# Kernel optimization log

Hardware: AMD Instinct MI355X
Metric: run time of the kernel (lower is better)

The kernel has to match this reference:

```python
"""Hybrid streaming-encoder trunk: 4 layers of a chunk-causal residual stack.

Even layers: differential attention (ALiBi, block-causal chunk mask) and RWKV-7 time mixing
run as parallel head groups behind one combined input projection and one output projection.
Odd layers: multi-scale retention in chunkwise-recurrent form.
Every layer is wrapped in a macaron pair of half-step SwiGLU FFNs, and every sub-layer uses
sandwich RMSNorm (pre-norm on the input, post-norm on the output before the residual add).

Input  x: (BATCH, SEQ, D_MODEL) float32
Output  : (BATCH, SEQ, D_MODEL)
"""
import math
import jax, jax.numpy as jnp
from jax import lax

D_MODEL = 1024
BATCH = 8
SEQ = 4096
DEPTH = 4

CHUNK = 64
Q_BLOCK = 128
D_FF = 2816
NORM_EPS = 1e-6

A_HEADS = 4
A_QK_DIM = 64
A_V_DIM = 2 * A_QK_DIM
A_WIDTH = A_HEADS * A_V_DIM
A_COLS = 3 * A_WIDTH

B_HEAD_DIM = 64
B_WIDTH = D_MODEL - A_WIDTH
B_HEADS = B_WIDTH // B_HEAD_DIM
B_DECAY_RANK = 64
B_A_RANK = 64
B_GATE_RANK = 128
B_VRES_RANK = 32
B_LN_EPS = 64e-5
B_COLS = 3 * B_WIDTH + B_DECAY_RANK + B_A_RANK + B_GATE_RANK
B_SPLITS = [B_WIDTH, 2 * B_WIDTH, 3 * B_WIDTH, 3 * B_WIDTH + B_DECAY_RANK,
            3 * B_WIDTH + B_DECAY_RANK + B_A_RANK]
EVEN_IN = A_COLS + B_COLS

C_HEADS = 4
C_QK_DIM = D_MODEL // C_HEADS
C_V_DIM = 2 * C_QK_DIM
C_QK_WIDTH = C_HEADS * C_QK_DIM
C_V_WIDTH = C_HEADS * C_V_DIM
ODD_IN = 2 * C_QK_WIDTH + 2 * C_V_WIDTH

N_EVEN = (DEPTH + 1) // 2
N_ODD = DEPTH // 2


def rms_norm(x, g, eps=NORM_EPS):
    xf = x.astype(jnp.float32)
    y = xf * lax.rsqrt(jnp.mean(xf * xf, axis=-1, keepdims=True) + eps)
    return (y * g.astype(jnp.float32)).astype(x.dtype)


def swiglu(x, w_gu, w_d):
    gate, up = jnp.split(x @ w_gu, 2, axis=-1)
    return (jax.nn.silu(gate) * up) @ w_d


def token_shift(z, mu):
    z_prev = jnp.pad(z, ((0, 0), (1, 0), (0, 0)))[:, :-1]
    return z + (z_prev - z) * mu


def diff_attention(q, k, v, lam):
    S_ = q.shape[1]
    q = q * (A_QK_DIM ** -0.5)
    slopes = 2.0 ** (-8.0 / A_HEADS * jnp.arange(1, A_HEADS + 1, dtype=jnp.float32))
    pos = jnp.arange(S_)
    chunk_id = pos // CHUNK
    outs = []
    for s0 in range(0, S_, Q_BLOCK):
        kend = s0 + Q_BLOCK
        scores = jnp.einsum('bqhmd,bkhmd->bhmqk', q[:, s0:kend], k[:, :kend]).astype(jnp.float32)
        dist = jnp.abs(pos[s0:kend][:, None] - pos[:kend][None, :]).astype(jnp.float32)
        bias = -slopes[:, None, None, None] * dist
        allowed = chunk_id[:kend][None, :] <= chunk_id[s0:kend][:, None]
        scores = jnp.where(allowed, scores + bias, -jnp.inf)
        p = jax.nn.softmax(scores, axis=-1)
        p = p[:, :, 0] - lam * p[:, :, 1]
        outs.append(jnp.einsum('bhqk,bkhe->bqhe', p.astype(v.dtype), v[:, :kend]))
    return jnp.concatenate(outs, axis=1)


def rwkv7_recurrence(r, w, k, v, kk, a):
    Bn, _, H, N = r.shape

    def step(state, inp):
        r_t, w_t, k_t, v_t, kk_t, a_t = inp
        sa = jnp.einsum('bhvk,bhk->bhv', state, -kk_t)
        state = (state * w_t[:, :, None, :]
                 + sa[..., None] * (kk_t * a_t)[:, :, None, :]
                 + v_t[..., None] * k_t[:, :, None, :])
        return state, jnp.einsum('bhvk,bhk->bhv', state, r_t)

    xs = tuple(jnp.moveaxis(t, 1, 0) for t in (r, w, k, v, kk, a))
    state0 = jnp.zeros((Bn, H, N, N), jnp.float32)
    _, y = lax.scan(step, state0, xs)
    return jnp.moveaxis(y, 0, 1)


def head_group_norm(y, w, b):
    Bn, S_ = y.shape[:2]
    mean = jnp.mean(y, axis=-1, keepdims=True)
    var = jnp.mean(jnp.square(y - mean), axis=-1, keepdims=True)
    yn = (y - mean) * lax.rsqrt(var + B_LN_EPS)
    return yn.reshape(Bn, S_, -1) * w + b


def rwkv7_time_mix(zb, mu, vec, w_up, a_up, g_up, v_first, vres):
    Bn, S_, _ = zb.shape
    f32 = jnp.float32
    zs = token_shift(zb.astype(f32), mu.astype(f32))
    r, k, v, xw, xa, xg = jnp.split(zs, B_SPLITS, axis=-1)
    w0, a0, k_k, k_a, r_k, ln_w, ln_b = vec.astype(f32)
    w = -jax.nn.softplus(-(w0 + jnp.tanh(xw) @ w_up.astype(f32))) - 0.5
    decay = jnp.exp(-jnp.exp(w))
    if vres is not None:
        v0, v_down, v_up = vres
        v = v + (v_first - v) * jax.nn.sigmoid(v0.astype(f32) + (v @ v_down.astype(f32)) @ v_up.astype(f32))
    a = jax.nn.sigmoid(a0 + xa @ a_up.astype(f32))
    g = jax.nn.sigmoid(xg) @ g_up.astype(f32)
    heads = lambda t: t.reshape(Bn, S_, B_HEADS, B_HEAD_DIM)
    kk = heads(k * k_k)
    kk = kk / jnp.maximum(jnp.sqrt(jnp.sum(kk * kk, axis=-1, keepdims=True)), 1e-12)
    k = k * (1.0 + (a - 1.0) * k_a)
    rh, kh, vh = heads(r), heads(k), heads(v)
    y = rwkv7_recurrence(rh, heads(decay), kh, vh, kk, heads(a))
    y = head_group_norm(y, ln_w, ln_b)
    r_k_h = r_k.reshape(B_HEADS, B_HEAD_DIM)
    bonus = jnp.sum(rh * kh * r_k_h, axis=-1, keepdims=True) * vh
    y = y + bonus.reshape(Bn, S_, B_WIDTH)
    return y * g, v


def diff_rwkv_mixer(h, w_in, w_out, lam_vecs, subln, lam_init, mu, vec, w_up, a_up, g_up, v_first, vres):
    Bn, S_, _ = h.shape
    z = h @ w_in
    za, zb = z[..., :A_COLS], z[..., A_COLS:]
    qa, ka, va = jnp.split(za, 3, axis=-1)
    qa = qa.reshape(Bn, S_, A_HEADS, 2, A_QK_DIM)
    ka = ka.reshape(Bn, S_, A_HEADS, 2, A_QK_DIM)
    va = va.reshape(Bn, S_, A_HEADS, A_V_DIM)
    lv = lam_vecs.astype(jnp.float32)
    lam = jnp.exp(jnp.sum(lv[0] * lv[1])) - jnp.exp(jnp.sum(lv[2] * lv[3])) + lam_init
    oa = diff_attention(qa, ka, va, lam)
    oa = rms_norm(oa, subln) * (1.0 - lam_init)
    ob, v_b = rwkv7_time_mix(zb, mu, vec, w_up, a_up, g_up, v_first, vres)
    mix = jnp.concatenate([oa.reshape(Bn, S_, A_WIDTH), ob.astype(h.dtype)], axis=-1)
    return mix @ w_out, v_b


def retention(q, k, v):
    Bn, S_, H, _ = q.shape
    dk, dv = q.shape[-1], v.shape[-1]
    n_chunks = S_ // CHUNK
    log_g = jnp.log(1.0 - 2.0 ** (-5.0 - jnp.arange(H, dtype=jnp.float32)))
    idx = jnp.arange(CHUNK, dtype=jnp.float32)
    intra = jnp.exp(log_g[:, None, None] * jnp.abs(idx[:, None] - idx[None, :]))
    q_decay = jnp.exp(log_g[:, None] * (idx + 1.0))
    k_decay = jnp.exp(log_g[:, None] * (CHUNK - 1.0 - idx))
    chunk_decay = jnp.exp(log_g * CHUNK)

    def to_chunks(t):
        return t.reshape(Bn, n_chunks, CHUNK, H, t.shape[-1]).transpose(1, 0, 3, 2, 4)

    def step(state, inp):
        qc, kc, vc = inp
        scores = jnp.einsum('bhid,bhjd->bhij', qc, kc) * intra
        y = (jnp.einsum('bhij,bhjv->bhiv', scores, vc)
             + jnp.einsum('bhid,bhdv->bhiv', qc, state) * q_decay[:, :, None])
        state = (state * chunk_decay[:, None, None]
                 + jnp.einsum('bhjd,bhjv->bhdv', kc * k_decay[:, :, None], vc))
        return state, y

    state0 = jnp.zeros((Bn, H, dk, dv), jnp.float32)
    _, y = lax.scan(step, state0, (to_chunks(q), to_chunks(k), to_chunks(v)))
    return y.transpose(1, 0, 3, 2, 4).reshape(Bn, S_, H, dv)


def retention_mixer(h, w_in, w_out):
    Bn, S_, _ = h.shape
    z = (h @ w_in).astype(jnp.float32)
    q, k, v, g = jnp.split(z, [C_QK_WIDTH, 2 * C_QK_WIDTH, 2 * C_QK_WIDTH + C_V_WIDTH], axis=-1)
    q = q.reshape(Bn, S_, C_HEADS, C_QK_DIM)
    k = k.reshape(Bn, S_, C_HEADS, C_QK_DIM) * (C_QK_DIM ** -0.5)
    v = v.reshape(Bn, S_, C_HEADS, C_V_DIM)
    y = retention(q, k, v)
    y = y * lax.rsqrt(jnp.mean(y * y, axis=-1, keepdims=True) + NORM_EPS)
    y = jax.nn.silu(g) * y.reshape(Bn, S_, C_V_WIDTH)
    return y.astype(h.dtype) @ w_out


def setup_inputs(seed: int = 0) -> dict:
    key = jax.random.key(seed)
    ks = jax.random.split(key, 24)
    nrm = lambda k, shape, s: s * jax.random.normal(k, shape, jnp.float32)
    x = nrm(ks[0], (BATCH, SEQ, D_MODEL), 1.0)
    norms = 1.0 + nrm(ks[1], (DEPTH, 6, D_MODEL), 0.05)
    ffn_wgu = nrm(ks[2], (DEPTH, 2, D_MODEL, 2 * D_FF), D_MODEL ** -0.5)
    ffn_wd = nrm(ks[3], (DEPTH, 2, D_FF, D_MODEL), D_FF ** -0.5)
    even_w_in = nrm(ks[4], (N_EVEN, D_MODEL, EVEN_IN), D_MODEL ** -0.5)
    even_w_out = nrm(ks[5], (N_EVEN, D_MODEL, D_MODEL), D_MODEL ** -0.5)
    diff_lam = nrm(ks[6], (N_EVEN, 4, A_QK_DIM), 0.1)
    diff_subln = 1.0 + nrm(ks[7], (N_EVEN, A_V_DIM), 0.05)
    rwkv_mu = jax.random.uniform(ks[8], (N_EVEN, B_COLS), jnp.float32)
    vshape = (N_EVEN, B_WIDTH)
    w0 = jnp.linspace(-6.0, -1.0, B_WIDTH, dtype=jnp.float32)[None, :] + nrm(ks[9], vshape, 0.1)
    a0 = nrm(ks[10], vshape, 0.1)
    k_k = 0.85 + nrm(ks[11], vshape, 0.05)
    k_a = 1.0 + nrm(ks[12], vshape, 0.05)
    r_k = nrm(ks[13], vshape, 0.1)
    ln_w = 1.0 + nrm(ks[14], vshape, 0.05)
    ln_b = nrm(ks[15], vshape, 0.02)
    rwkv_vec = jnp.stack([w0, a0, k_k, k_a, r_k, ln_w, ln_b], axis=1)
    rwkv_w_up = nrm(ks[16], (N_EVEN, B_DECAY_RANK, B_WIDTH), 0.1 * B_DECAY_RANK ** -0.5)
    rwkv_a_up = nrm(ks[17], (N_EVEN, B_A_RANK, B_WIDTH), 0.5 * B_A_RANK ** -0.5)
    rwkv_g_up = nrm(ks[18], (N_EVEN, B_GATE_RANK, B_WIDTH), B_GATE_RANK ** -0.5)
    rwkv_v0 = nrm(ks[19], (N_EVEN - 1, B_WIDTH), 0.1)
    rwkv_v_down = nrm(ks[20], (N_EVEN - 1, B_WIDTH, B_VRES_RANK), B_WIDTH ** -0.5)
    rwkv_v_up = nrm(ks[21], (N_EVEN - 1, B_VRES_RANK, B_WIDTH), 0.5 * B_VRES_RANK ** -0.5)
    odd_w_in = nrm(ks[22], (N_ODD, D_MODEL, ODD_IN), D_MODEL ** -0.5)
    odd_w_out = nrm(ks[23], (N_ODD, C_V_WIDTH, D_MODEL), C_V_WIDTH ** -0.5)
    return {'x': x, 'norms': norms, 'ffn_wgu': ffn_wgu, 'ffn_wd': ffn_wd,
            'even_w_in': even_w_in, 'even_w_out': even_w_out,
            'diff_lam': diff_lam, 'diff_subln': diff_subln,
            'rwkv_mu': rwkv_mu, 'rwkv_vec': rwkv_vec,
            'rwkv_w_up': rwkv_w_up, 'rwkv_a_up': rwkv_a_up, 'rwkv_g_up': rwkv_g_up,
            'rwkv_v0': rwkv_v0, 'rwkv_v_down': rwkv_v_down, 'rwkv_v_up': rwkv_v_up,
            'odd_w_in': odd_w_in, 'odd_w_out': odd_w_out}


def reference(x, norms, ffn_wgu, ffn_wd, even_w_in, even_w_out, diff_lam, diff_subln,
              rwkv_mu, rwkv_vec, rwkv_w_up, rwkv_a_up, rwkv_g_up,
              rwkv_v0, rwkv_v_down, rwkv_v_up, odd_w_in, odd_w_out):
    v_first = None
    for i in range(DEPTH):
        g = norms[i]
        x = x + 0.5 * rms_norm(swiglu(rms_norm(x, g[0]), ffn_wgu[i, 0], ffn_wd[i, 0]), g[1])
        h = rms_norm(x, g[2])
        j = i // 2
        if i % 2 == 0:
            lam_init = 0.8 - 0.6 * math.exp(-0.3 * i)
            vres = None if j == 0 else (rwkv_v0[j - 1], rwkv_v_down[j - 1], rwkv_v_up[j - 1])
            mix, v_b = diff_rwkv_mixer(h, even_w_in[j], even_w_out[j], diff_lam[j], diff_subln[j],
                                       lam_init, rwkv_mu[j], rwkv_vec[j], rwkv_w_up[j],
                                       rwkv_a_up[j], rwkv_g_up[j], v_first, vres)
            if j == 0:
                v_first = v_b
        else:
            mix = retention_mixer(h, odd_w_in[j], odd_w_out[j])
        x = x + rms_norm(mix, g[3])
        x = x + 0.5 * rms_norm(swiglu(rms_norm(x, g[4]), ffn_wgu[i, 1], ffn_wd[i, 1]), g[5])
    return x
```

## Files before the change

### kernel.hip

```cpp
#include <hip/hip_runtime.h>
#include <hip/hip_cooperative_groups.h>
#include <cstdio>
#include <cstdint>
namespace cg = cooperative_groups;

#define LAS __attribute__((address_space(3)))
#define DI __device__ __forceinline__
typedef unsigned short bf16_t;
typedef short bf16x8 __attribute__((ext_vector_type(8)));
typedef short s16x4 __attribute__((ext_vector_type(4)));
typedef float f32x4 __attribute__((ext_vector_type(4)));
typedef float f32x2 __attribute__((ext_vector_type(2)));
typedef unsigned u32x4 __attribute__((ext_vector_type(4)));
typedef unsigned u32x2 __attribute__((ext_vector_type(2)));
typedef __bf16 bf16x2_t __attribute__((ext_vector_type(2)));

#ifndef DUP_MASK
#define DUP_MASK 0
#endif
#ifndef MK_PER_PHASE
#define MK_PER_PHASE 0
#endif

constexpr int M_TOK = 32768, SEQ = 4096, DM = 1024, DFF = 2816, NWAVES = 8, NTHR = 512;
constexpr int EVEN_IN = 3328, ODD_IN = 6144;
constexpr float NORM_EPS = 1e-6f;
constexpr float LOG2E = 1.4426950408889634f;

constexpr size_t MiB = 1u << 20;
constexpr size_t WS_CTL = 0, CTL_BYTES = 65536;
constexpr size_t WS_RINV = 1 * MiB;
constexpr size_t WS_WGU0 = 2 * MiB, WS_WD0 = 13 * MiB, WS_WIN = 19 * MiB, WS_WOUT = 31 * MiB, WS_WGU1 = 35 * MiB, WS_WD1 = 46 * MiB;
constexpr size_t WS_LORA = 51 * MiB + 512 * 1024;
constexpr size_t WS_VFIRST = 52 * MiB;
constexpr size_t WS_TMP = 84 * MiB;
constexpr size_t WS_XB = WS_TMP, WS_F = WS_TMP + 64 * MiB;
constexpr size_t WS_BIG = 212 * MiB;
constexpr size_t WS_H = WS_BIG, WS_ZODD = WS_BIG, WS_MIXE = WS_BIG + 112 * MiB, WS_ZEVEN = WS_BIG + 176 * MiB;
constexpr size_t WS_RW = WS_TMP;
constexpr size_t RW_STRIDE = (size_t)M_TOK * 512;
constexpr size_t WS_YB = WS_TMP;
constexpr size_t WS_END = 596 * MiB;

constexpr int LDS_MAIN = 131072, LDS_BYTES = LDS_MAIN + 256;

DI float bf2f(unsigned short b) { return __uint_as_float((unsigned)b << 16); }
DI unsigned cvtpk(float lo, float hi) { f32x2 v = {lo, hi}; bf16x2_t b = __builtin_convertvector(v, bf16x2_t); return __builtin_bit_cast(unsigned, b); }
DI bf16_t f2bf(float f) { return (bf16_t)(cvtpk(f, 0.f) & 0xffffu); }
DI float wave_sum(float v) {
#pragma unroll
  for (int o = 1; o < 64; o <<= 1) v += __shfl_xor(v, o);
  return v;
}
DI float sigmoidf_(float x) { return __builtin_amdgcn_rcpf(1.f + __builtin_amdgcn_exp2f(-x * LOG2E)); }
DI float siluf_(float x) { return x * sigmoidf_(x); }
DI float tanhf_(float x) { return 2.f * sigmoidf_(2.f * x) - 1.f; }
DI void unpack8(const bf16x8 v, float (&f)[8]) {
#pragma unroll
  for (int e = 0; e < 8; ++e) f[e] = bf2f((unsigned short)v[e]);
}
#define MFMA16(a, b, c) __builtin_amdgcn_mfma_f32_16x16x32_bf16((a), (b), (c), 0, 0, 0)
typedef short v4i16_t __attribute__((ext_vector_type(4)));
DI s16x4 tr_read(const LAS unsigned char* p) { return __builtin_bit_cast(s16x4, __builtin_amdgcn_ds_read_tr16_b64_v4i16((LAS v4i16_t*)p)); }
DI bf16x8 comb8(s16x4 lo, s16x4 hi) { return __builtin_shufflevector(lo, hi, 0, 1, 2, 3, 4, 5, 6, 7); }
template <int CTRL> DI float dppf(float v) { return __builtin_bit_cast(float, __builtin_amdgcn_update_dpp(0, __builtin_bit_cast(int, v), CTRL, 0xF, 0xF, true)); }
DI float row16_sum(float v) {
  v += dppf<0xB1>(v); v += dppf<0x4E>(v); v += dppf<0x141>(v); v += dppf<0x140>(v); return v;
}

namespace pg8 {
constexpr int BM = 256, BK = 64, HALF = 128, HTB = HALF * BK * 2, STAGE_BYTES = 8 * HTB, NXCD = 8, WGM = 8;
__host__ __device__ __forceinline__ int lds_byte(int r, int c) { const int st = (r >> 4) * 2 + (c >> 5), rr = r & 15, cc = c & 31, ob = rr * 64 + cc * 2; return st * 1024 + (ob ^ (((ob >> 9) & 1) << 5)); }
__host__ __device__ __forceinline__ void stage_rc(int b, int& R, int& C) { const int st = b / 1024, sb = b % 1024, swz = sb ^ (((sb >> 9) & 1) << 5); R = (st >> 1) * 16 + swz / 64; C = (st & 1) * 32 + (swz % 64) / 2; }
__host__ __device__ __forceinline__ int perm32(int rho) { const int n = rho >> 4, i = rho & 15; return 8 * (i >> 2) + 4 * n + (i & 3); }
struct Unit { int pm, pn; };
struct Gemm { const bf16_t* A; const bf16_t* Bt; int M, N, K, lda, ldb; };
struct StaticOrder {
  int nM, nN, nwg, G, c;
  __device__ void init(int M, int N, int G_, int c_) { nM = M / BM; nN = N / BM; nwg = nM * nN; G = G_; c = c_; }
  __device__ bool next(int i, Unit& u) const {
    const long L = (long)i * G + c; if (L >= nwg) return false;
    int wgid = (int)L; { const int q = nwg / NXCD, r = nwg % NXCD, xcd = wgid % NXCD, off = wgid / NXCD; wgid = (xcd < r ? xcd * (q + 1) : r * (q + 1) + (xcd - r) * q) + off; }
    const int nig = WGM * nN, gid = wgid / nig, fm = gid * WGM, gsz = (nM - fm) < WGM ? (nM - fm) : WGM;
    u.pm = fm + ((wgid % nig) % gsz); u.pn = (wgid % nig) / gsz; return true;
  }
};
template <int MODE> struct Epi {
  static constexpr bool PERM = true;
  bf16_t* O; int ldc; const float* rs;
  DI void operator()(const f32x4 (&acc)[2][2][4][2], const Unit& u, int wr, int wc, int fr, int fq) const {
    const int row0 = u.pm * BM + wr * 64 + fr;
    if constexpr (MODE == 2) {
      const int col0 = u.pn * HALF + wc * 32 + 8 * fq;
#pragma unroll
      for (int ai = 0; ai < 2; ++ai)
#pragma unroll
        for (int m = 0; m < 4; ++m) {
          const int row = row0 + ai * HALF + m * 16; const float r = rs[row];
          f32x4 g0 = acc[ai][0][m][0] * r, g1 = acc[ai][0][m][1] * r, u0 = acc[ai][1][m][0] * r, u1 = acc[ai][1][m][1] * r;
          float h[8];
#pragma unroll
          for (int e = 0; e < 4; ++e) { h[e] = siluf_(g0[e]) * u0[e]; h[4 + e] = siluf_(g1[e]) * u1[e]; }
          u32x4 w; w.x = cvtpk(h[0], h[1]); w.y = cvtpk(h[2], h[3]); w.z = cvtpk(h[4], h[5]); w.w = cvtpk(h[6], h[7]);
          *(u32x4*)(O + (size_t)row * ldc + col0) = w;
        }
    } else {
      const int col0 = u.pn * BM + wc * 32 + 8 * fq;
#pragma unroll
      for (int ai = 0; ai < 2; ++ai)
#pragma unroll
        for (int m = 0; m < 4; ++m) {
          const int row = row0 + ai * HALF + m * 16; float r = 1.f; if constexpr (MODE == 1) r = rs[row];
          bf16_t* rowp = O + (size_t)row * ldc + col0;
#pragma unroll
          for (int bj = 0; bj < 2; ++bj) { f32x4 v0 = acc[ai][bj][m][0] * r, v1 = acc[ai][bj][m][1] * r;
            u32x4 w; w.x = cvtpk(v0[0], v0[1]); w.y = cvtpk(v0[2], v0[3]); w.z = cvtpk(v1[0], v1[1]); w.w = cvtpk(v1[2], v1[3]);
            *(u32x4*)(rowp + bj * HALF) = w; }
        }
    }
  }
};

struct EpiRT {
  static constexpr bool PERM = true;
  int mode; bf16_t* O; int ldc; const float* rs;
  DI void operator()(const f32x4 (&acc)[2][2][4][2], const Unit& u, int wr, int wc, int fr, int fq) const {
    if (mode == 2) { Epi<2> e{O, ldc, rs}; e(acc, u, wr, wc, fr, fq); }
    else if (mode == 1) { Epi<1> e{O, ldc, rs}; e(acc, u, wr, wc, fr, fq); }
    else { Epi<0> e{O, ldc, rs}; e(acc, u, wr, wc, fr, fq); }
  }
};

template <class EpiT>
DI void gemm_phase(LAS unsigned char* lds, const Gemm g, const StaticOrder& S, const EpiT& E) {
  const int tid = threadIdx.x, wid = __builtin_amdgcn_readfirstlane(tid >> 6), lane = tid & 63, wr = wid >> 2, wc = wid & 3, fr = lane & 15, fq = lane >> 4;
  const int K = g.K, nt = K / BK;
  unsigned voffA[2], voffB[2];
#pragma unroll
  for (int i = 0; i < 2; ++i) { int R, C; stage_rc(tid * 16 + i * 8192, R, C); const int Rb = EpiT::PERM ? ((R & ~31) + perm32(R & 31)) : R;
    voffA[i] = (unsigned)(R * g.lda + C) * 2u; voffB[i] = (unsigned)(Rb * g.ldb + C) * 2u; }
  const size_t kstep = (size_t)(BK * 2);
  const size_t hstepA = (size_t)HALF * g.lda * 2, hstepB = (size_t)HALF * g.ldb * 2;
  const size_t tstepA = 2 * hstepA, tstepB = 2 * hstepB;
  const unsigned ldsw = (unsigned)wid * 1024u;
  const int aoff = lds_byte(wr * 64 + fr, fq * 8), boff = lds_byte(wc * 32 + fr, fq * 8);
#define PG8_SA(b, h) (((b) * 2 + (h)) * HTB)
#define PG8_SB(b, h) ((4 + (b) * 2 + (h)) * HTB)
#define PG8_STAGE(bufoff, gbase, voff) do { _Pragma("unroll") for (int _i = 0; _i < 2; ++_i) \
    __builtin_amdgcn_global_load_lds((const unsigned*)((const char*)(gbase) + (voff)[_i]), (LAS unsigned*)(lds + (bufoff) + ldsw + _i * 8192), 16, 0, 0); } while (0)
#define PG8_LDA(dst, b, h) do { _Pragma("unroll") for (int m = 0; m < 4; ++m) _Pragma("unroll") for (int k = 0; k < 2; ++k) dst[m][k] = *(const LAS bf16x8*)(lds + PG8_SA(b, h) + aoff + m * 2048 + k * 1024); } while (0)
#define PG8_LDB(dst, b, h) do { _Pragma("unroll") for (int n = 0; n < 2; ++n) _Pragma("unroll") for (int k = 0; k < 2; ++k) dst[n][k] = *(const LAS bf16x8*)(lds + PG8_SB(b, h) + boff + n * 2048 + k * 1024); } while (0)
#define PG8_MMA(ai, bj, At, Bt) do { __builtin_amdgcn_s_setprio(1); _Pragma("unroll") for (int m = 0; m < 4; ++m) _Pragma("unroll") for (int n = 0; n < 2; ++n) _Pragma("unroll") for (int k = 0; k < 2; ++k) \
    acc[ai][bj][m][n] = __builtin_amdgcn_mfma_f32_16x16x32_bf16(Bt[n][k], At[m][k], acc[ai][bj][m][n], 0, 0, 0); __builtin_amdgcn_s_setprio(0); } while (0)
#define PG8_WAIT_V(n) asm volatile("s_waitcnt vmcnt(" #n ")" ::: "memory")
#define PG8_WAIT_L(n) asm volatile("s_waitcnt lgkmcnt(" #n ")" ::: "memory")
#define PG8_BAR __builtin_amdgcn_s_barrier()
#define PG8_SCHED __builtin_amdgcn_sched_barrier(0)
  Unit cur, nxt; int ui = 0;
  if (!S.next(0, cur)) return;
  f32x4 acc[2][2][4][2];
#pragma unroll
  for (int a = 0; a < 2; ++a)
#pragma unroll
    for (int b = 0; b < 2; ++b)
#pragma unroll
      for (int m = 0; m < 4; ++m)
#pragma unroll
        for (int n = 0; n < 2; ++n) acc[a][b][m][n] = (f32x4){0.f, 0.f, 0.f, 0.f};
  bf16x8 At[4][2], B0[2][2], B1[2][2];
  const char* cA = (const char*)g.A + (size_t)cur.pm * tstepA; const char* cB = (const char*)g.Bt + (size_t)cur.pn * tstepB;
  PG8_STAGE(PG8_SB(0, 0), cB, voffB); PG8_STAGE(PG8_SB(0, 1), cB + hstepB, voffB); PG8_STAGE(PG8_SA(0, 0), cA, voffA); PG8_STAGE(PG8_SA(0, 1), cA + hstepA, voffA);
  if (wr == 1) PG8_BAR;
  PG8_WAIT_V(2); PG8_BAR;
  PG8_STAGE(PG8_SB(1, 0), cB + kstep, voffB); PG8_STAGE(PG8_SA(1, 0), cA + kstep, voffA); PG8_STAGE(PG8_SB(1, 1), cB + hstepB + kstep, voffB);
  PG8_WAIT_V(6); PG8_BAR;
  for (;;) {
    const bool has_next = S.next(ui + 1, nxt);
    const char* nA = has_next ? (const char*)g.A + (size_t)nxt.pm * tstepA : cA; const char* nB = has_next ? (const char*)g.Bt + (size_t)nxt.pn * tstepB : cB;
    for (int t = 0; t < nt; t += 2) {
      const bool last = (t == nt - 2);
      const char* a1 = cA + (size_t)(t + 1) * kstep;
      const char* a2 = last ? nA : cA + (size_t)(t + 2) * kstep; const char* b2 = last ? nB : cB + (size_t)(t + 2) * kstep;
      const char* a3 = a2 + kstep; const char* b3 = b2 + kstep;
      PG8_LDB(B0, 0, 0); PG8_LDB(B1, 0, 1); PG8_SCHED; PG8_LDA(At, 0, 0); PG8_STAGE(PG8_SA(1, 1), a1 + hstepA, voffA);
      PG8_WAIT_V(8); PG8_WAIT_L(0); PG8_BAR; PG8_MMA(0, 0, At, B0); PG8_MMA(0, 1, At, B1); PG8_BAR; PG8_SCHED;
      PG8_LDA(At, 0, 1); PG8_STAGE(PG8_SB(0, 0), b2, voffB); PG8_STAGE(PG8_SB(0, 1), b2 + hstepB, voffB); PG8_STAGE(PG8_SA(0, 0), a2, voffA);
      PG8_WAIT_V(8); PG8_WAIT_L(0); PG8_BAR; PG8_MMA(1, 0, At, B0); PG8_MMA(1, 1, At, B1); PG8_BAR; PG8_SCHED;
      PG8_LDB(B0, 1, 0); PG8_LDB(B1, 1, 1); PG8_SCHED; PG8_LDA(At, 1, 0); PG8_STAGE(PG8_SA(0, 1), a2 + hstepA, voffA);
      PG8_WAIT_V(8); PG8_WAIT_L(0); PG8_BAR; PG8_MMA(0, 0, At, B0); PG8_MMA(0, 1, At, B1); PG8_BAR; PG8_SCHED;
      PG8_LDA(At, 1, 1); PG8_STAGE(PG8_SB(1, 0), b3, voffB); PG8_STAGE(PG8_SB(1, 1), b3 + hstepB, voffB); PG8_STAGE(PG8_SA(1, 0), a3, voffA);
      PG8_WAIT_V(8); PG8_WAIT_L(0); PG8_BAR; PG8_MMA(1, 0, At, B0); PG8_MMA(1, 1, At, B1); PG8_BAR; PG8_SCHED;
    }
    if (wr == 0) PG8_BAR;
    E(acc, cur, wr, wc, fr, fq);
    if (!has_next) break;
#pragma unroll
    for (int a = 0; a < 2; ++a)
#pragma unroll
      for (int b = 0; b < 2; ++b)
#pragma unroll
        for (int m = 0; m < 4; ++m)
#pragma unroll
          for (int n = 0; n < 2; ++n) acc[a][b][m][n] = (f32x4){0.f, 0.f, 0.f, 0.f};
    cur = nxt; cA = nA; cB = nB; ++ui;
    if (wr == 1) PG8_BAR;
  }
  PG8_WAIT_V(0);
  PG8_BAR;
#undef PG8_SA
#undef PG8_SB
#undef PG8_STAGE
#undef PG8_LDA
#undef PG8_LDB
#undef PG8_MMA
#undef PG8_WAIT_V
#undef PG8_WAIT_L
#undef PG8_BAR
#undef PG8_SCHED
}
}

struct Args { const float* in[18]; float* out; unsigned char* ws; int ph_lo, ph_hi; };
struct Ctx {
  LAS unsigned char* lds;
  int tid, lane, wave, G, bid, z;
  unsigned char* ws; float* out;
};
enum { IN_X = 0, IN_NORMS, IN_WGU, IN_WD, IN_EWIN, IN_EWOUT, IN_LAM, IN_SUBLN, IN_MU, IN_VEC, IN_WUP, IN_AUP, IN_GUP, IN_V0, IN_VDOWN, IN_VUP, IN_OWIN, IN_OWOUT };

DI void transpose_item(const float* W, int K, int N, bf16_t* WT, int mode, const float* gain, int sc_lo, int sc_hi, float sc, LAS float* scr, int item, int lane) {
  const int nblk = N / 32, kb = item / nblk, nb = item % nblk, k0 = 64 * kb, n0 = 32 * nb;
  const float cs = (n0 >= sc_lo && n0 < sc_hi) ? sc : 1.f;
#pragma unroll 8
  for (int i = 0; i < 32; ++i) { const int kk = 2 * i + (lane >> 5); const float gk = gain ? gain[k0 + kk] * cs : cs;
    scr[kk * 33 + (lane & 31)] = W[(size_t)(k0 + kk) * N + n0 + (lane & 31)] * gk; }
  asm volatile("s_waitcnt lgkmcnt(0)" ::: "memory");
  int d0 = n0;
  if (mode == 1) d0 = (n0 < DFF) ? 256 * (n0 / 128) + (n0 % 128) : 256 * ((n0 - DFF) / 128) + 128 + ((n0 - DFF) % 128);
  const int c = lane & 7;
#pragma unroll
  for (int j = 0; j < 4; ++j) { const int n = (lane >> 3) + 8 * j; const LAS float* s = scr + (8 * c) * 33 + n;
    u32x4 o; o.x = cvtpk(s[0 * 33], s[1 * 33]); o.y = cvtpk(s[2 * 33], s[3 * 33]); o.z = cvtpk(s[4 * 33], s[5 * 33]); o.w = cvtpk(s[6 * 33], s[7 * 33]);
    *(u32x4*)(WT + (size_t)(d0 + n) * K + k0 + 8 * c) = o; }
  asm volatile("s_waitcnt lgkmcnt(0)" ::: "memory");
}

DI void convert_layer(const Ctx& c, const Args& a, int L) {
  LAS float* scr = (LAS float*)(c.lds + c.wave * 16384);
  const int gw = c.bid * NWAVES + c.wave, NGW = c.G * NWAVES;
  const bool even = (L & 1) == 0; const int j = L >> 1;
  const float* norms = a.in[c.z + IN_NORMS] + (size_t)L * 6 * DM;
  const float* wgu0 = a.in[c.z + IN_WGU] + (size_t)(L * 2 + 0) * DM * 2 * DFF; const float* wgu1 = a.in[c.z + IN_WGU] + (size_t)(L * 2 + 1) * DM * 2 * DFF;
  const float* wd0 = a.in[c.z + IN_WD] + (size_t)(L * 2 + 0) * DFF * DM; const float* wd1 = a.in[c.z + IN_WD] + (size_t)(L * 2 + 1) * DFF * DM;
  const float* win = even ? a.in[c.z + IN_EWIN] + (size_t)j * DM * EVEN_IN : a.in[c.z + IN_OWIN] + (size_t)j * DM * ODD_IN;
  const float* wout = even ? a.in[c.z + IN_EWOUT] + (size_t)j * DM * DM : a.in[c.z + IN_OWOUT] + (size_t)j * 2048 * DM;
  const int NIN = even ? EVEN_IN : ODD_IN, KOUT = even ? DM : 2048;
  const int I_GU = (DM / 64) * (2 * DFF / 32), I_D = (DFF / 64) * (DM / 32), I_IN = (DM / 64) * (NIN / 32), I_OUT = (KOUT / 64) * (DM / 32);
  const int NIT = 2 * I_GU + 2 * I_D + I_IN + I_OUT;
  bf16_t* WGU0 = (bf16_t*)(c.ws + WS_WGU0); bf16_t* WGU1 = (bf16_t*)(c.ws + WS_WGU1); bf16_t* WD0 = (bf16_t*)(c.ws + WS_WD0); bf16_t* WD1 = (bf16_t*)(c.ws + WS_WD1);
  bf16_t* WIN = (bf16_t*)(c.ws + WS_WIN); bf16_t* WOUT = (bf16_t*)(c.ws + WS_WOUT);
  if (even) {
    bf16_t* WUPT = (bf16_t*)(c.ws + WS_LORA); bf16_t* AUPT = WUPT + 512 * 64; bf16_t* GUPT = AUPT + 512 * 64; bf16_t* VDT = GUPT + 512 * 128; bf16_t* VUPT = VDT + 32 * 512;
    const float* w_up = a.in[c.z + IN_WUP] + (size_t)j * 64 * 512; const float* a_up = a.in[c.z + IN_AUP] + (size_t)j * 64 * 512; const float* g_up = a.in[c.z + IN_GUP] + (size_t)j * 128 * 512;
    const int NS = 16 + 16 + 32 + (j > 0 ? 8 : 0);
    for (int it = gw; it < NS; it += NGW) {
      int r = it;
      if (r < 16) { transpose_item(w_up, 64, 512, WUPT, 0, nullptr, 0, 0, 1.f, scr, r, c.lane); continue; } r -= 16;
      if (r < 16) { transpose_item(a_up, 64, 512, AUPT, 0, nullptr, 0, 0, 1.f, scr, r, c.lane); continue; } r -= 16;
      if (r < 32) { transpose_item(g_up, 128, 512, GUPT, 0, nullptr, 0, 0, 1.f, scr, r, c.lane); continue; } r -= 32;
      transpose_item(a.in[c.z + IN_VDOWN] + (size_t)(j - 1) * 512 * 32, 512, 32, VDT, 0, nullptr, 0, 0, 1.f, scr, r, c.lane);
    }
    if (j > 0) { const float* v_up = a.in[c.z + IN_VUP] + (size_t)(j - 1) * 32 * 512;
      for (int e = c.bid * NTHR + c.tid; e < 32 * 512; e += c.G * NTHR) { const int n = e >> 5, k = e & 31; VUPT[e] = f2bf(v_up[(size_t)k * 512 + n]); } }
  }
  for (int it = gw; it < NIT; it += NGW) {
    int r = it;
    if (r < I_GU) { transpose_item(wgu0, DM, 2 * DFF, WGU0, 1, norms + 0 * DM, 0, 0, 1.f, scr, r, c.lane); continue; } r -= I_GU;
    if (r < I_GU) { transpose_item(wgu1, DM, 2 * DFF, WGU1, 1, norms + 4 * DM, 0, 0, 1.f, scr, r, c.lane); continue; } r -= I_GU;
    if (r < I_D) { transpose_item(wd0, DFF, DM, WD0, 0, nullptr, 0, 0, 1.f, scr, r, c.lane); continue; } r -= I_D;
    if (r < I_D) { transpose_item(wd1, DFF, DM, WD1, 0, nullptr, 0, 0, 1.f, scr, r, c.lane); continue; } r -= I_D;
    if (r < I_IN) { transpose_item(win, DM, NIN, WIN, 0, norms + 2 * DM, even ? 0 : 1024, even ? 0 : 2048, 0.0625f, scr, r, c.lane); continue; } r -= I_IN;
    transpose_item(wout, KOUT, DM, WOUT, 0, nullptr, 0, 0, 1.f, scr, r, c.lane);
  }
}

DI void rowpass(const Ctx& c, const float* xin, const bf16_t* F, const float* gain, float coef) {
  const int gw = c.bid * NWAVES + c.wave, NGW = c.G * NWAVES;
  bf16_t* XB = (bf16_t*)(c.ws + WS_XB); float* RINV = (float*)(c.ws + WS_RINV);
  f32x4 gv[4];
  if (F) {
#pragma unroll
    for (int j = 0; j < 4; ++j) gv[j] = *(const f32x4*)(gain + 256 * j + 4 * c.lane);
  }
  for (int row = gw; row < M_TOK; row += NGW) {
    const f32x4* xr = (const f32x4*)(xin + (size_t)row * DM) + c.lane;
    f32x4 v[4];
#pragma unroll
    for (int j = 0; j < 4; ++j) v[j] = xr[64 * j];
    if (F) {
      const u32x2* fr = (const u32x2*)(F + (size_t)row * DM) + c.lane;
      f32x4 f[4]; float ss = 0.f;
#pragma unroll
      for (int j = 0; j < 4; ++j) { const u32x2 w = fr[64 * j];
        f[j] = (f32x4){__uint_as_float(w.x << 16), __uint_as_float(w.x & 0xffff0000u), __uint_as_float(w.y << 16), __uint_as_float(w.y & 0xffff0000u)};
        ss += (f[j].x * f[j].x + f[j].y * f[j].y) + (f[j].z * f[j].z + f[j].w * f[j].w); }
      const float r = coef * __builtin_amdgcn_rsqf(wave_sum(ss) * (1.f / DM) + NORM_EPS);
#pragma unroll
      for (int j = 0; j < 4; ++j) v[j] = v[j] + f[j] * gv[j] * r;
    }
    float s2 = 0.f;
#pragma unroll
    for (int j = 0; j < 4; ++j) s2 += (v[j].x * v[j].x + v[j].y * v[j].y) + (v[j].z * v[j].z + v[j].w * v[j].w);
    s2 = wave_sum(s2);
    f32x4* xo = (f32x4*)(c.out + (size_t)row * DM) + c.lane;
    u32x2* xb = (u32x2*)(XB + (size_t)row * DM) + c.lane;
#pragma unroll
    for (int j = 0; j < 4; ++j) { xo[64 * j] = v[j]; u32x2 w; w.x = cvtpk(v[j].x, v[j].y); w.y = cvtpk(v[j].z, v[j].w); xb[64 * j] = w; }
    if (c.lane == 0) RINV[row] = __builtin_amdgcn_rsqf(s2 * (1.f / DM) + NORM_EPS);
  }
}

DI f32x4 ld_bf4(const bf16_t* p) { const u32x2 w = *(const u32x2*)p; return (f32x4){__uint_as_float(w.x << 16), __uint_as_float(w.x & 0xffff0000u), __uint_as_float(w.y << 16), __uint_as_float(w.y & 0xffff0000u)}; }
DI void st_bf4(bf16_t* p, f32x4 v) { u32x2 w; w.x = cvtpk(v.x, v.y); w.y = cvtpk(v.z, v.w); *(u32x2*)p = w; }
DI void rwkv_prep(const Ctx& c, const Args& a, int j) {
  const bf16_t* Z = (const bf16_t*)(c.ws + WS_ZEVEN);
  bf16_t* RW = (bf16_t*)(c.ws + WS_RW);
  bf16_t* VF = (bf16_t*)(c.ws + WS_VFIRST);
  const bf16_t* WUPT = (const bf16_t*)(c.ws + WS_LORA); const bf16_t* AUPT = WUPT + 512 * 64; const bf16_t* GUPT = AUPT + 512 * 64;
  const bf16_t* VDT = GUPT + 512 * 128; const bf16_t* VUPT = VDT + 32 * 512;
  const float* mu = a.in[c.z + IN_MU] + (size_t)j * 1792;
  const float* vec = a.in[c.z + IN_VEC] + (size_t)j * 7 * 512;
  const bool vres = j > 0;
  const float* v0p = a.in[c.z + IN_V0] + (size_t)(j > 0 ? j - 1 : 0) * 512;
  constexpr int XS = 528, VS = 1040, US = 80;
  LAS unsigned char* xsb = c.lds; LAS unsigned char* vsb = c.lds + 16896; LAS unsigned char* ub = c.lds + 50176;
  const int tid = c.tid, lane = c.lane, w = c.wave, l15 = lane & 15, quad = lane >> 4;
  for (int u = c.bid; u < M_TOK / 32; u += c.G) {
    const int t0 = u * 32; const bool first = (t0 % SEQ) == 0;
    __syncthreads();
    {
      const int cc = tid & 255, tg = tid >> 8; const float m = mu[1536 + cc];
      const int tb = t0 + tg * 16;
      float prev = (first && tg == 0) ? 0.f : bf2f(Z[(size_t)(tb - 1) * EVEN_IN + 3072 + cc]);
#pragma unroll 4
      for (int i = 0; i < 16; ++i) { const float cur = bf2f(Z[(size_t)(tb + i) * EVEN_IN + 3072 + cc]); const float zs = cur + (prev - cur) * m; prev = cur;
        const float val = cc < 64 ? tanhf_(zs) : (cc < 128 ? zs : sigmoidf_(zs)); *(LAS bf16_t*)(xsb + (tg * 16 + i) * XS + cc * 2) = f2bf(val); }
    }
    __syncthreads();
#pragma unroll 1
    for (int tt = 0; tt < 2; ++tt) {
      const int t = t0 + 16 * tt + l15; const bool tfirst = (t % SEQ) == 0;
      const LAS unsigned char* xr = xsb + (16 * tt + l15) * XS + quad * 16;
      float ss = 0.f;
#pragma unroll 2
      for (int ct = 0; ct < 4; ++ct) {
        const int col = 64 * w + 16 * ct + 4 * quad;
        const size_t wr = (size_t)(64 * w + 16 * ct + l15);
        f32x4 x = {0.f, 0.f, 0.f, 0.f}, z = x;
#pragma unroll
        for (int ks = 0; ks < 2; ++ks) x = MFMA16(*(const bf16x8*)(WUPT + wr * 64 + 32 * ks + 8 * quad), *(const LAS bf16x8*)(xr + ks * 64), x);
#pragma unroll
        for (int ks = 0; ks < 4; ++ks) z = MFMA16(*(const bf16x8*)(GUPT + wr * 128 + 32 * ks + 8 * quad), *(const LAS bf16x8*)(xr + 256 + ks * 64), z);
        const bf16_t* zp = Z + (size_t)t * EVEN_IN + 1536 + col;
        const f32x4 cr = ld_bf4(zp), ck = ld_bf4(zp + 512), cv = ld_bf4(zp + 1024);
        f32x4 pr = {0.f, 0.f, 0.f, 0.f}, pk = pr, pv = pr;
        if (!tfirst) { pr = ld_bf4(zp - EVEN_IN); pk = ld_bf4(zp - EVEN_IN + 512); pv = ld_bf4(zp - EVEN_IN + 1024); }
        const f32x4 mr = *(const f32x4*)(mu + col), mk = *(const f32x4*)(mu + 512 + col), mv = *(const f32x4*)(mu + 1024 + col);
        const f32x4 w0 = *(const f32x4*)(vec + col), k_k = *(const f32x4*)(vec + 1024 + col);
        const f32x4 rr = cr + (pr - cr) * mr, k1 = ck + (pk - ck) * mk, vv = cv + (pv - cv) * mv;
        f32x4 ew;
#pragma unroll
        for (int e = 0; e < 4; ++e) ew[e] = 0.60653065971f * sigmoidf_(w0[e] + x[e]);
        const f32x4 kkr = k1 * k_k; ss += (kkr.x * kkr.x + kkr.y * kkr.y) + (kkr.z * kkr.z + kkr.w * kkr.w);
        const size_t o = (size_t)t * 512 + col;
        st_bf4(RW + 0 * RW_STRIDE + o, ew); st_bf4(RW + 4 * RW_STRIDE + o, rr); st_bf4(RW + 6 * RW_STRIDE + o, z);
        if (!vres) { st_bf4(RW + 5 * RW_STRIDE + o, vv); st_bf4(VF + o, vv); }
        else { u32x2 wv; wv.x = cvtpk(vv.x, vv.y); wv.y = cvtpk(vv.z, vv.w); *(LAS u32x2*)(vsb + (16 * tt + l15) * VS + col * 2) = wv; }
      }
      ss += __shfl_xor(ss, 16); ss += __shfl_xor(ss, 32);
      const float rinv = 1.f / fmaxf(sqrtf(ss), 1e-12f);
#pragma unroll 2
      for (int ct = 0; ct < 4; ++ct) {
        const int col = 64 * w + 16 * ct + 4 * quad;
        const size_t wr = (size_t)(64 * w + 16 * ct + l15);
        f32x4 y = {0.f, 0.f, 0.f, 0.f};
#pragma unroll
        for (int ks = 0; ks < 2; ++ks) y = MFMA16(*(const bf16x8*)(AUPT + wr * 64 + 32 * ks + 8 * quad), *(const LAS bf16x8*)(xr + 128 + ks * 64), y);
        const bf16_t* zp = Z + (size_t)t * EVEN_IN + 1536 + 512 + col;
        const f32x4 ck = ld_bf4(zp); f32x4 pk = {0.f, 0.f, 0.f, 0.f};
        if (!tfirst) pk = ld_bf4(zp - EVEN_IN);
        const f32x4 mk = *(const f32x4*)(mu + 512 + col), a0 = *(const f32x4*)(vec + 512 + col);
        const f32x4 k_k = *(const f32x4*)(vec + 1024 + col), k_a = *(const f32x4*)(vec + 1536 + col);
        const f32x4 k1 = ck + (pk - ck) * mk;
        f32x4 a1;
#pragma unroll
        for (int e = 0; e < 4; ++e) a1[e] = sigmoidf_(a0[e] + y[e]);
        const f32x4 kk = k1 * k_k * rinv;
        const f32x4 kmod = k1 * (1.f + (a1 - 1.f) * k_a);
        const size_t o = (size_t)t * 512 + col;
        st_bf4(RW + 1 * RW_STRIDE + o, kk); st_bf4(RW + 2 * RW_STRIDE + o, kk * a1); st_bf4(RW + 3 * RW_STRIDE + o, kmod);
      }
    }
    if (vres) {
      __syncthreads();
      if (w < 4) { const int mt = w >> 1, tt = w & 1; f32x4 acc = {0.f, 0.f, 0.f, 0.f};
#pragma unroll 4
        for (int ks = 0; ks < 16; ++ks) acc = MFMA16(*(const bf16x8*)(VDT + (size_t)(16 * mt + l15) * 512 + 32 * ks + 8 * quad), *(const LAS bf16x8*)(vsb + (16 * tt + l15) * VS + (32 * ks + 8 * quad) * 2), acc);
        u32x2 wv; wv.x = cvtpk(acc.x, acc.y); wv.y = cvtpk(acc.z, acc.w); *(LAS u32x2*)(ub + (16 * tt + l15) * US + (16 * mt + 4 * quad) * 2) = wv; }
      __syncthreads();
#pragma unroll 2
      for (int ct = 0; ct < 4; ++ct) {
        const int col = 64 * w + 16 * ct + 4 * quad;
        const bf16x8 fu = *(const bf16x8*)(VUPT + (size_t)(64 * w + 16 * ct + l15) * 32 + 8 * quad);
        const f32x4 v0 = *(const f32x4*)(v0p + col);
#pragma unroll
        for (int tt = 0; tt < 2; ++tt) {
          f32x4 sacc = {0.f, 0.f, 0.f, 0.f};
          sacc = MFMA16(fu, *(const LAS bf16x8*)(ub + (16 * tt + l15) * US + quad * 16), sacc);
          const size_t o = (size_t)(t0 + 16 * tt + l15) * 512 + col;
          const u32x2 wv = *(const LAS u32x2*)(vsb + (16 * tt + l15) * VS + col * 2);
          const f32x4 vv = {__uint_as_float(wv.x << 16), __uint_as_float(wv.x & 0xffff0000u), __uint_as_float(wv.y << 16), __uint_as_float(wv.y & 0xffff0000u)};
          const f32x4 vf = ld_bf4(VF + o); f32x4 r;
#pragma unroll
          for (int e = 0; e < 4; ++e) r[e] = vv[e] + (vf[e] - vv[e]) * sigmoidf_(v0[e] + sacc[e]);
          st_bf4(RW + 5 * RW_STRIDE + o, r);
        }
      }
    }
  }
}

DI void rwkv_scan_item(const Ctx& c, int item) {
  const int bh = item >> 2, qtr = item & 3, b = bh >> 3, h = bh & 7;
  const bf16_t* RW = (const bf16_t*)(c.ws + WS_RW);
  bf16_t* MIX = (bf16_t*)(c.ws + WS_MIXE);
  const int tid = c.tid, lane = c.lane, rg = lane >> 4, c4 = lane & 15, row = (c.wave & 3) * 4 + rg;
  constexpr int BUF_F = 32 * 320 + 32 * 16;
  LAS float* buf0 = (LAS float*)c.lds;
  LAS float* ybuf = (LAS float*)c.lds + 2 * BUF_F;
  const size_t tokbase = (size_t)b * SEQ;
  const int i2 = tid & 255;
  const int l_step = i2 >> 3, l_c8 = i2 & 7, l_arr = tid >> 8;
  const bf16_t* src01 = RW + (size_t)l_arr * RW_STRIDE + (tokbase + l_step) * 512 + h * 64 + l_c8 * 8;
  const int vid = tid - 256;
  const bf16_t* srcv = RW + 5 * RW_STRIDE + (tokbase + ((vid >> 1) & 31)) * 512 + h * 64 + qtr * 16 + (vid & 1) * 8;
  bf16x8 p0, p1, p2;
  auto issue = [&](int ch) {
    const size_t off = (size_t)ch * 32 * 512;
    p0 = *(const bf16x8*)(src01 + off); p1 = *(const bf16x8*)(src01 + 2 * RW_STRIDE + off);
    if (tid < 256) p2 = *(const bf16x8*)(src01 + 4 * RW_STRIDE + off);
    else if (tid < 320) p2 = *(const bf16x8*)(srcv + off);
  };
  auto stash = [&](int bsel) {
    LAS float* B = buf0 + bsel * BUF_F;
    float f[8];
    { unpack8(p0, f); LAS float* d = B + l_step * 320 + l_arr * 64 + l_c8 * 8;
      if (l_arr == 0) {
#pragma unroll
        for (int e = 0; e < 8; ++e) f[e] = __builtin_amdgcn_exp2f(-f[e] * LOG2E);
      } else {
#pragma unroll
        for (int e = 0; e < 8; ++e) f[e] = -f[e];
      }
      *(LAS f32x4*)d = (f32x4){f[0], f[1], f[2], f[3]}; *(LAS f32x4*)(d + 4) = (f32x4){f[4], f[5], f[6], f[7]}; }
    { unpack8(p1, f); LAS float* d = B + l_step * 320 + (l_arr + 2) * 64 + l_c8 * 8;
      *(LAS f32x4*)d = (f32x4){f[0], f[1], f[2], f[3]}; *(LAS f32x4*)(d + 4) = (f32x4){f[4], f[5], f[6], f[7]}; }
    if (tid < 256) { unpack8(p2, f); LAS float* d = B + l_step * 320 + 4 * 64 + l_c8 * 8;
      *(LAS f32x4*)d = (f32x4){f[0], f[1], f[2], f[3]}; *(LAS f32x4*)(d + 4) = (f32x4){f[4], f[5], f[6], f[7]}; }
    else if (tid < 320) { unpack8(p2, f); LAS float* d = B + 32 * 320 + (vid >> 1) * 16 + (vid & 1) * 8;
      *(LAS f32x4*)d = (f32x4){f[0], f[1], f[2], f[3]}; *(LAS f32x4*)(d + 4) = (f32x4){f[4], f[5], f[6], f[7]}; }
  };
  __syncthreads();
  issue(0); stash(0);
  if (1 < SEQ / 32) issue(1);
  __syncthreads();
  f32x2 S0 = {0.f, 0.f}, S1 = {0.f, 0.f};
#pragma unroll 1
  for (int ch = 0; ch < SEQ / 32; ++ch) {
    if (ch + 1 < SEQ / 32) stash((ch + 1) & 1);
    if (ch + 2 < SEQ / 32) issue(ch + 2);
    LAS float* yb = ybuf + (ch & 1) * 512;
    if (c.wave < 4) {
      const LAS float* B = buf0 + (ch & 1) * BUF_F;
      const LAS float* Lb = B + c4 * 4; const LAS float* Vb = B + 32 * 320 + row;
      float yk0 = 0.f, yk1 = 0.f;
      f32x4 dw = *(const LAS f32x4*)(Lb), nk = *(const LAS f32x4*)(Lb + 64), ka = *(const LAS f32x4*)(Lb + 128), kv = *(const LAS f32x4*)(Lb + 192), rv = *(const LAS f32x4*)(Lb + 256);
      float vv = Vb[0];
#pragma unroll
      for (int s = 0; s < 32; ++s) {
        f32x4 dwn = dw, nkn = nk, kan = ka, kvn = kv, rvn = rv; float vvn = vv;
        if (s + 1 < 32) { const LAS float* L = Lb + (s + 1) * 320;
          dwn = *(const LAS f32x4*)(L); nkn = *(const LAS f32x4*)(L + 64); kan = *(const LAS f32x4*)(L + 128); kvn = *(const LAS f32x4*)(L + 192); rvn = *(const LAS f32x4*)(L + 256);
          vvn = Vb[(s + 1) * 16]; }
        __builtin_amdgcn_sched_barrier(0);
        f32x2 t = S0 * (f32x2){nk.x, nk.y}; t = S1 * (f32x2){nk.z, nk.w} + t;
        const float sa = row16_sum(t.x + t.y);
        const f32x2 tk0 = (f32x2){kv.x, kv.y} * vv, tk1 = (f32x2){kv.z, kv.w} * vv;
        S0 = S0 * (f32x2){dw.x, dw.y} + tk0; S1 = S1 * (f32x2){dw.z, dw.w} + tk1;
        S0 = (f32x2){ka.x, ka.y} * sa + S0; S1 = (f32x2){ka.z, ka.w} * sa + S1;
        f32x2 u = S0 * (f32x2){rv.x, rv.y}; u = S1 * (f32x2){rv.z, rv.w} + u;
        const float y = row16_sum(u.x + u.y);
        if (s < 16) yk0 = (c4 == s) ? y : yk0; else yk1 = (c4 == s - 16) ? y : yk1;
        __builtin_amdgcn_sched_barrier(0);
        dw = dwn; nk = nkn; ka = kan; kv = kvn; rv = rvn; vv = vvn;
      }
      yb[c4 * 16 + row] = yk0; yb[(16 + c4) * 16 + row] = yk1;
    }
    __syncthreads();
    if (tid < 256) { const int s = tid >> 3, r2 = (tid & 7) * 2; const float y0 = yb[s * 16 + r2], y1 = yb[s * 16 + r2 + 1];
      *(unsigned*)(MIX + (tokbase + ch * 32 + s) * 1024 + 512 + h * 64 + qtr * 16 + r2) = cvtpk(y0, y1); }
  }
}

DI void attn_unit(const Ctx& c, const Args& a, int j, int b, int h, int c2, float lam, float lam_init) {
  const bf16_t* Z = (const bf16_t*)(c.ws + WS_ZEVEN) + (size_t)b * SEQ * EVEN_IN;
  bf16_t* MIX = (bf16_t*)(c.ws + WS_MIXE) + (size_t)b * SEQ * 1024;
  const float* subln = a.in[c.z + IN_SUBLN] + (size_t)j * 128;
  const int tid = c.tid, lane = c.lane, wave = c.wave, l15 = lane & 15, quad = lane >> 4, q_ = l15 >> 2, p_ = l15 & 3;
  const int q0 = 128 * c2 + 16 * wave, my_chunk = 2 * c2 + (wave >> 2), nkt = 2 * c2 + 2;
  constexpr int RS = 272, IMG = 64 * RS, BUFB = 2 * IMG;
  bf16x8 qf[2][2];
#pragma unroll
  for (int m = 0; m < 2; ++m)
#pragma unroll
    for (int ks = 0; ks < 2; ++ks) qf[m][ks] = *(const bf16x8*)(Z + (size_t)(q0 + l15) * EVEN_IN + h * 128 + m * 64 + ks * 32 + quad * 8);
  f32x4 o[2][8];
#pragma unroll
  for (int m = 0; m < 2; ++m)
#pragma unroll
    for (int d = 0; d < 8; ++d) o[m][d] = (f32x4){0.f, 0.f, 0.f, 0.f};
  float mrun[2] = {-1e30f, -1e30f}, lrun[2] = {0.f, 0.f};
  const float slope2 = __builtin_amdgcn_exp2f(-2.f * (float)(h + 1)) * LOG2E, sc2 = 0.125f * LOG2E;
  u32x4 pf[4];
  const int prow = tid >> 4, pc16 = tid & 15;
  const bf16_t* ksrc = Z + (size_t)prow * EVEN_IN + 512 + h * 128 + pc16 * 8;
  auto issue = [&](int kt) {
    const bf16_t* s = ksrc + (size_t)kt * 64 * EVEN_IN;
    pf[0] = *(const u32x4*)(s); pf[1] = *(const u32x4*)(s + (size_t)32 * EVEN_IN);
    pf[2] = *(const u32x4*)(s + 512); pf[3] = *(const u32x4*)(s + (size_t)32 * EVEN_IN + 512);
  };
  auto stash = [&](int bsel) {
    LAS unsigned char* B = c.lds + bsel * BUFB + prow * RS + pc16 * 16;
    *(LAS u32x4*)(B) = pf[0]; *(LAS u32x4*)(B + 32 * RS) = pf[1]; *(LAS u32x4*)(B + IMG) = pf[2]; *(LAS u32x4*)(B + IMG + 32 * RS) = pf[3];
  };
  issue(0); stash(0);
  __syncthreads();
#pragma unroll 1
  for (int kt = 0; kt < nkt; ++kt) {
    const bool has_next = kt + 1 < nkt;
    if (has_next) issue(kt + 1);
    if (kt <= my_chunk) {
      const LAS unsigned char* Kb = c.lds + (kt & 1) * BUFB; const LAS unsigned char* Vb = Kb + IMG;
      f32x4 s[2][4];
#pragma unroll
      for (int m = 0; m < 2; ++m)
#pragma unroll
        for (int t16 = 0; t16 < 4; ++t16) { f32x4 acc = {0.f, 0.f, 0.f, 0.f};
#pragma unroll
          for (int ks = 0; ks < 2; ++ks) { const bf16x8 kf = *(const LAS bf16x8*)(Kb + (16 * t16 + l15) * RS + (m * 64 + ks * 32 + quad * 8) * 2); acc = MFMA16(kf, qf[m][ks], acc); }
          s[m][t16] = acc; }
      const float dbase = (float)(q0 + l15 - 64 * kt - 4 * quad);
      bf16x8 pfr[2][2];
#pragma unroll
      for (int m = 0; m < 2; ++m) {
        float mx = -1e30f;
#pragma unroll
        for (int t16 = 0; t16 < 4; ++t16)
#pragma unroll
          for (int e = 0; e < 4; ++e) { const float d = __builtin_fabsf(dbase - (float)(16 * t16 + e)); const float v = s[m][t16][e] * sc2 - slope2 * d; s[m][t16][e] = v; mx = fmaxf(mx, v); }
        mx = fmaxf(mx, __shfl_xor(mx, 16)); mx = fmaxf(mx, __shfl_xor(mx, 32));
        const float mnew = fmaxf(mrun[m], mx), alpha = __builtin_amdgcn_exp2f(mrun[m] - mnew); mrun[m] = mnew;
        float ps = 0.f;
#pragma unroll
        for (int t16 = 0; t16 < 4; ++t16)
#pragma unroll
          for (int e = 0; e < 4; ++e) { const float p = __builtin_amdgcn_exp2f(s[m][t16][e] - mnew); s[m][t16][e] = p; ps += p; }
        lrun[m] = lrun[m] * alpha + ps;
#pragma unroll
        for (int d = 0; d < 8; ++d) o[m][d] = o[m][d] * alpha;
#pragma unroll
        for (int s2 = 0; s2 < 2; ++s2) { u32x4 w; w.x = cvtpk(s[m][2 * s2][0], s[m][2 * s2][1]); w.y = cvtpk(s[m][2 * s2][2], s[m][2 * s2][3]);
          w.z = cvtpk(s[m][2 * s2 + 1][0], s[m][2 * s2 + 1][1]); w.w = cvtpk(s[m][2 * s2 + 1][2], s[m][2 * s2 + 1][3]); pfr[m][s2] = __builtin_bit_cast(bf16x8, w); }
      }
#pragma unroll
      for (int s2 = 0; s2 < 2; ++s2)
#pragma unroll
        for (int d = 0; d < 8; ++d) {
          const LAS unsigned char* vp = Vb + (32 * s2 + 4 * quad + q_) * RS + (16 * d + 4 * p_) * 2;
          const bf16x8 vf = comb8(tr_read(vp), tr_read(vp + 16 * RS));
          o[0][d] = MFMA16(vf, pfr[0][s2], o[0][d]); o[1][d] = MFMA16(vf, pfr[1][s2], o[1][d]);
        }
    }
    if (has_next) stash((kt + 1) & 1);
    __syncthreads();
  }
  float inv[2];
#pragma unroll
  for (int m = 0; m < 2; ++m) { float l = lrun[m]; l += __shfl_xor(l, 16); l += __shfl_xor(l, 32); inv[m] = 1.f / l; }
  const float i1 = lam * inv[1];
  float ss = 0.f;
#pragma unroll
  for (int d = 0; d < 8; ++d)
#pragma unroll
    for (int e = 0; e < 4; ++e) { const float v = o[0][d][e] * inv[0] - o[1][d][e] * i1; o[0][d][e] = v; ss += v * v; }
  ss += __shfl_xor(ss, 16); ss += __shfl_xor(ss, 32);
  const float rn = __builtin_amdgcn_rsqf(ss * (1.f / 128.f) + NORM_EPS) * (1.f - lam_init);
  bf16_t* orow = MIX + (size_t)(q0 + l15) * 1024 + h * 128 + 4 * quad;
#pragma unroll
  for (int d = 0; d < 8; ++d) { const f32x4 g = *(const f32x4*)(subln + 16 * d + 4 * quad);
    u32x2 w; w.x = cvtpk(o[0][d][0] * rn * g.x, o[0][d][1] * rn * g.y); w.y = cvtpk(o[0][d][2] * rn * g.z, o[0][d][3] * rn * g.w);
    *(u32x2*)(orow + 16 * d) = w; }
}

DI void attn_phase(const Ctx& c, const Args& a, int j, int layer, unsigned* counter) {
  const float* lv = a.in[c.z + IN_LAM] + (size_t)j * 4 * 64;
  const float lam_init = 0.8f - 0.6f * __expf(-0.3f * (float)layer);
  const float d1 = wave_sum(lv[c.lane] * lv[64 + c.lane]), d2 = wave_sum(lv[128 + c.lane] * lv[192 + c.lane]);
  const float lam = __expf(d1) - __expf(d2) + lam_init;
  LAS int* qw = (LAS int*)(c.lds + LDS_MAIN + 64);
  const int x = c.bid & 7;
  unsigned* cnt = counter + x;
  for (;;) {
    __syncthreads();
    if (c.tid == 0) *qw = (int)atomicAdd(cnt, 1u);
    __syncthreads();
    const int item = *qw;
    if (item >= 128) break;
    const int c2 = 31 - (item & 31), bh = x * 4 + (item >> 5);
    attn_unit(c, a, j, bh >> 2, bh & 3, c2, lam, lam_init);
  }
}

DI void rwkv_post(const Ctx& c, const Args& a, int j) {
  const bf16_t* RW = (const bf16_t*)(c.ws + WS_RW);
  bf16_t* MIX = (bf16_t*)(c.ws + WS_MIXE);
  const float* vec = a.in[c.z + IN_VEC] + (size_t)j * 7 * 512;
  const int gw = c.bid * NWAVES + c.wave, NGW = c.G * NWAVES;
  for (int p = gw; p < M_TOK * 8; p += NGW) {
    const int t = p >> 3, h = p & 7, cc = h * 64 + c.lane; const size_t o = (size_t)t * 512 + cc;
    const float y = bf2f(MIX[(size_t)t * 1024 + 512 + cc]);
    const float r = bf2f(RW[4 * RW_STRIDE + o]), k = bf2f(RW[3 * RW_STRIDE + o]), v = bf2f(RW[5 * RW_STRIDE + o]), g = bf2f(RW[6 * RW_STRIDE + o]);
    const float mean = wave_sum(y) * (1.f / 64.f), d = y - mean, var = wave_sum(d * d) * (1.f / 64.f);
    const float yn = d * __builtin_amdgcn_rsqf(var + 64e-5f) * vec[5 * 512 + cc] + vec[6 * 512 + cc];
    const float bonus = wave_sum(r * k * vec[4 * 512 + cc]) * v;
    MIX[(size_t)t * 1024 + 512 + cc] = f2bf((yn + bonus) * g);
  }
}

DI void retention_unit(const Ctx& c, int bh, int slice) {
  const int b = bh >> 2, h = bh & 3;
  const bf16_t* Z = (const bf16_t*)(c.ws + WS_ZODD) + (size_t)b * SEQ * ODD_IN;
  bf16_t* YB = (bf16_t*)(c.ws + WS_YB) + (size_t)b * SEQ * 2048 + h * 512 + slice * 64;
  const int tid = c.tid, lane = c.lane, wave = c.wave, l15 = lane & 15, quad = lane >> 4, q_ = l15 >> 2, p_ = l15 & 3;
  constexpr int RQ = 528, RV = 144;
  LAS unsigned char* Qi = c.lds; LAS unsigned char* Ki = c.lds + 33792; LAS unsigned char* Vi = c.lds + 67584; LAS unsigned char* Vdi = c.lds + 76800;
  LAS unsigned char* Sci = c.lds + 86016; LAS unsigned char* Si = c.lds + 95232;
  const float log2g = __log2f(1.f - __builtin_amdgcn_exp2f(-5.f - (float)h));
  const float cd = __builtin_amdgcn_exp2f(log2g * 64.f);
  f32x4 st[2][4];
#pragma unroll
  for (int mt = 0; mt < 2; ++mt)
#pragma unroll
    for (int nt = 0; nt < 4; ++nt) st[mt][nt] = (f32x4){0.f, 0.f, 0.f, 0.f};
  u32x4 pq[4], pk[4], pv;
  const int prow = tid >> 5, pc = tid & 31;
  const bf16_t* qsrc = Z + (size_t)prow * ODD_IN + h * 256 + pc * 8;
  const int vrow = tid >> 3, vc = tid & 7;
  const bf16_t* vsrc = Z + (size_t)vrow * ODD_IN + 2048 + h * 512 + slice * 64 + vc * 8;
  auto issue = [&](int ch) {
    const size_t off = (size_t)ch * 64 * ODD_IN;
#pragma unroll
    for (int i = 0; i < 4; ++i) { pq[i] = *(const u32x4*)(qsrc + off + (size_t)(16 * i) * ODD_IN); pk[i] = *(const u32x4*)(qsrc + off + (size_t)(16 * i) * ODD_IN + 1024); }
    pv = *(const u32x4*)(vsrc + off);
  };
  auto stash = [&]() {
#pragma unroll
    for (int i = 0; i < 4; ++i) { *(LAS u32x4*)(Qi + (prow + 16 * i) * RQ + pc * 16) = pq[i]; *(LAS u32x4*)(Ki + (prow + 16 * i) * RQ + pc * 16) = pk[i]; }
    *(LAS u32x4*)(Vi + vrow * RV + vc * 16) = pv;
  };
  __syncthreads();
  issue(0);
  for (int i = tid; i < 33792 / 16; i += NTHR) *(LAS u32x4*)(Si + i * 16) = (u32x4){0u, 0u, 0u, 0u};
  stash();
  __syncthreads();
#pragma unroll 1
  for (int ch = 0; ch < 64; ++ch) {
    if (ch + 1 < 64) issue(ch + 1);
    {
      const int it = wave >> 1;
#pragma unroll
      for (int jj2 = 0; jj2 < 2; ++jj2) { const int jt = 2 * (wave & 1) + jj2; f32x4 acc = {0.f, 0.f, 0.f, 0.f};
#pragma unroll
        for (int ks = 0; ks < 8; ++ks) { const bf16x8 kf = *(const LAS bf16x8*)(Ki + (16 * jt + l15) * RQ + (32 * ks + 8 * quad) * 2);
          const bf16x8 qf = *(const LAS bf16x8*)(Qi + (16 * it + l15) * RQ + (32 * ks + 8 * quad) * 2); acc = MFMA16(kf, qf, acc); }
        const int i = 16 * it + l15, j0 = 16 * jt + 4 * quad; float v[4];
#pragma unroll
        for (int e = 0; e < 4; ++e) v[e] = acc[e] * __builtin_amdgcn_exp2f(log2g * __builtin_fabsf((float)(i - j0 - e)));
        u32x2 w; w.x = cvtpk(v[0], v[1]); w.y = cvtpk(v[2], v[3]); *(LAS u32x2*)(Sci + i * RV + j0 * 2) = w; }
      { const bf16x8 v8 = *(const LAS bf16x8*)(Vi + vrow * RV + vc * 16); float f[8]; unpack8(v8, f); const float kd = __builtin_amdgcn_exp2f(log2g * (float)(63 - vrow));
        u32x4 w; w.x = cvtpk(f[0] * kd, f[1] * kd); w.y = cvtpk(f[2] * kd, f[3] * kd); w.z = cvtpk(f[4] * kd, f[5] * kd); w.w = cvtpk(f[6] * kd, f[7] * kd);
        *(LAS u32x4*)(Vdi + vrow * RV + vc * 16) = w; }
    }
    __syncthreads();
    {
      const int et = wave >> 1;
#pragma unroll
      for (int ii = 0; ii < 2; ++ii) { const int it2 = 2 * (wave & 1) + ii; f32x4 acc = {0.f, 0.f, 0.f, 0.f};
#pragma unroll
        for (int ks = 0; ks < 8; ++ks) { const bf16x8 sf = *(const LAS bf16x8*)(Si + (16 * et + l15) * RQ + (32 * ks + 8 * quad) * 2);
          const bf16x8 qf = *(const LAS bf16x8*)(Qi + (16 * it2 + l15) * RQ + (32 * ks + 8 * quad) * 2); acc = MFMA16(sf, qf, acc); }
        const float qd = __builtin_amdgcn_exp2f(log2g * (float)(16 * it2 + l15 + 1)); acc = acc * qd;
#pragma unroll
        for (int s = 0; s < 2; ++s) { const LAS unsigned char* vp = Vi + (32 * s + 8 * quad + q_) * RV + (16 * et + 4 * p_) * 2;
          const bf16x8 vf = comb8(tr_read(vp), tr_read(vp + 4 * RV));
          const bf16x8 sc = *(const LAS bf16x8*)(Sci + (16 * it2 + l15) * RV + (32 * s + 8 * quad) * 2); acc = MFMA16(vf, sc, acc); }
        u32x2 w; w.x = cvtpk(acc[0], acc[1]); w.y = cvtpk(acc[2], acc[3]);
        *(u32x2*)(YB + (size_t)(ch * 64 + 16 * it2 + l15) * 2048 + 16 * et + 4 * quad) = w; }
#pragma unroll
      for (int mt = 0; mt < 2; ++mt)
#pragma unroll
        for (int nt = 0; nt < 4; ++nt) st[mt][nt] = st[mt][nt] * cd;
#pragma unroll
      for (int s = 0; s < 2; ++s) { bf16x8 vd[4];
#pragma unroll
        for (int nt = 0; nt < 4; ++nt) { const LAS unsigned char* vp = Vdi + (32 * s + 8 * quad + q_) * RV + (16 * nt + 4 * p_) * 2; vd[nt] = comb8(tr_read(vp), tr_read(vp + 4 * RV)); }
#pragma unroll
        for (int mt = 0; mt < 2; ++mt) { const LAS unsigned char* kp = Ki + (32 * s + 8 * quad + q_) * RQ + (32 * wave + 16 * mt + 4 * p_) * 2;
          const bf16x8 kf = comb8(tr_read(kp), tr_read(kp + 4 * RQ));
#pragma unroll
          for (int nt = 0; nt < 4; ++nt) st[mt][nt] = MFMA16(kf, vd[nt], st[mt][nt]); } }
    }
    __syncthreads();
#pragma unroll
    for (int mt = 0; mt < 2; ++mt)
#pragma unroll
      for (int nt = 0; nt < 4; ++nt) { u32x2 w; w.x = cvtpk(st[mt][nt][0], st[mt][nt][1]); w.y = cvtpk(st[mt][nt][2], st[mt][nt][3]);
        *(LAS u32x2*)(Si + (16 * nt + l15) * RQ + (32 * wave + 16 * mt + 4 * quad) * 2) = w; }
    if (ch + 1 < 64) stash();
    __syncthreads();
  }
}

DI void retention_post(const Ctx& c) {
  const bf16_t* YB = (const bf16_t*)(c.ws + WS_YB);
  bf16_t* Z = (bf16_t*)(c.ws + WS_ZODD);
  const int gw = c.bid * NWAVES + c.wave, NGW = c.G * NWAVES;
  for (int p = gw; p < M_TOK * 4; p += NGW) {
    const int t = p >> 2, h = p & 3;
    const bf16x8 y8 = *(const bf16x8*)(YB + (size_t)t * 2048 + h * 512 + c.lane * 8);
    bf16_t* gp = Z + (size_t)t * ODD_IN + 4096 + h * 512 + c.lane * 8;
    const bf16x8 g8 = *(const bf16x8*)gp;
    float y[8], g[8]; unpack8(y8, y); unpack8(g8, g);
    float ss = 0.f;
#pragma unroll
    for (int e = 0; e < 8; ++e) ss += y[e] * y[e];
    const float rn = __builtin_amdgcn_rsqf(wave_sum(ss) * (1.f / 512.f) + NORM_EPS);
#pragma unroll
    for (int e = 0; e < 8; ++e) y[e] = siluf_(g[e]) * y[e] * rn;
    u32x4 w; w.x = cvtpk(y[0], y[1]); w.y = cvtpk(y[2], y[3]); w.z = cvtpk(y[4], y[5]); w.w = cvtpk(y[6], y[7]);
    *(u32x4*)gp = w;
  }
}

#define XB_TMO      128
#define XB_XCNT(j)  (256  + 64 * (j))
#define XB_XSUB(j)  (1280 + 64 * (j))
#define XB_XGEN(j)  (2304 + 64 * (j))
#define XB_TOP      3328
#define XB_TOPGEN   3392
#define XCD_BAR_WORDS 3456
#define XB_SPIN_CAP (1u << 18)
__device__ __forceinline__ unsigned xb_ld(unsigned* p)              { return __hip_atomic_load(p, __ATOMIC_RELAXED, __HIP_MEMORY_SCOPE_AGENT); }
__device__ __forceinline__ unsigned xb_add(unsigned* p, unsigned v) { return __hip_atomic_fetch_add(p, v, __ATOMIC_RELAXED, __HIP_MEMORY_SCOPE_AGENT); }
__device__ __forceinline__ unsigned xb_xcc_id() { return (unsigned)__builtin_amdgcn_s_getreg((3 << 11) | 20) & 0xFu; }
#define XB_SPIN(cond, bar) do { unsigned _sp = 0; while (cond) { __builtin_amdgcn_s_sleep(1); \
    if ((++_sp & 255u) == 0u) { if (xb_ld(&(bar)[XB_TMO])) break; if (_sp > XB_SPIN_CAP) { atomicAdd(&(bar)[XB_TMO], 1u); break; } } } } while (0)
struct XcdBarrier { unsigned* bar; unsigned x; volatile LAS unsigned* st; };
__device__ __forceinline__ XcdBarrier xcd_barrier_post(unsigned* bar, volatile LAS unsigned* st) {
    XcdBarrier b; b.bar = bar; b.x = xb_xcc_id(); b.st = st;
    if (threadIdx.x == 0) (void)xb_add(&bar[XB_XCNT(b.x)], 1u);
    return b;
}
__device__ __forceinline__ void xcd_barrier_complete(unsigned* bar, unsigned x, unsigned& nloc, unsigned& nx) {
    const unsigned G = gridDim.x * gridDim.y * gridDim.z;
    unsigned sum, cnt, mine, sp = 0u;
    for (;;) {
        sum = 0u; cnt = 0u; mine = 0u;
#pragma unroll
        for (unsigned j = 0; j < 16; ++j) { const unsigned c = xb_ld(&bar[XB_XCNT(j)]); sum += c; cnt += (c > 0u) ? 1u : 0u; mine = (j == x) ? c : mine; }
        if (sum == G) break;
        __builtin_amdgcn_s_sleep(1);
        if ((++sp & 255u) == 0u) { if (xb_ld(&bar[XB_TMO])) break; if (sp > XB_SPIN_CAP) { atomicAdd(&bar[XB_TMO], 1u); break; } }
    }
    nloc = mine > 0u ? mine : 1u; nx = cnt > 0u ? cnt : 1u;
}
__device__ __forceinline__ void xcd_barrier(const XcdBarrier& b) {
    asm volatile("s_waitcnt vmcnt(0)" ::: "memory");
    __syncthreads();
    if (threadIdx.x == 0) {
        unsigned* bar = b.bar;
        __builtin_amdgcn_s_waitcnt(0);
        unsigned nloc = b.st[0], nx = b.st[1];
        if (nloc == 0u) { xcd_barrier_complete(bar, b.x, nloc, nx); b.st[0] = nloc; b.st[1] = nx; }
        const unsigned old = xb_add(&bar[XB_XSUB(b.x)], 1u);
        const unsigned gen = old / nloc;
        if (old + 1u == (gen + 1u) * nloc) {
            __builtin_amdgcn_fence(__ATOMIC_RELEASE, "agent");
            asm volatile("s_waitcnt vmcnt(0)" ::: "memory");
            const unsigned og = xb_add(&bar[XB_TOP], 1u);
            const unsigned tg = og / nx;
            if (og + 1u == (tg + 1u) * nx) xb_add(&bar[XB_TOPGEN], 1u);
            else XB_SPIN(xb_ld(&bar[XB_TOPGEN]) == tg, bar);
            __builtin_amdgcn_fence(__ATOMIC_ACQUIRE, "agent");
            xb_add(&bar[XB_XGEN(b.x)], 1u);
            asm volatile("s_waitcnt vmcnt(0)" ::: "memory");
        } else {
            XB_SPIN(xb_ld(&bar[XB_XGEN(b.x)]) == gen, bar);
            __builtin_amdgcn_fence(__ATOMIC_ACQUIRE, "agent");
            asm volatile("s_waitcnt vmcnt(0)" ::: "memory");
        }
    }
    __syncthreads();
}

enum { T_CONV = 0, T_GU_A, T_DOWN_A, T_ROW1, T_WIN, T_PREP, T_SCAN, T_MIX, T_POST, T_WOUT, T_ROW3, T_GU_B, T_DOWN_B, T_RET, T_RETPOST, T_FINAL };
__global__ void __launch_bounds__(NTHR, 2) fwd_megakernel(Args args) {
  extern __shared__ __attribute__((aligned(16))) unsigned char lds_raw[];
  cg::grid_group grid = cg::this_grid();
  const int lo = args.ph_lo, hi = args.ph_hi;
  volatile LAS unsigned* bst = (volatile LAS unsigned*)((LAS unsigned char*)lds_raw + LDS_MAIN + 128);
  if (threadIdx.x < 2) bst[threadIdx.x] = 0u;
  __syncthreads();
  XcdBarrier xbar; xbar.bar = (unsigned*)(args.ws + WS_CTL) + 4096; xbar.x = 0; xbar.st = bst;
  if (!MK_PER_PHASE) xbar = xcd_barrier_post((unsigned*)(args.ws + WS_CTL) + 4096, bst);
#pragma unroll 1
  for (int ph = lo; ph < hi; ++ph) {
    Ctx c;
    { int tid = threadIdx.x, bid = blockIdx.x, G = gridDim.x, z = 0;
      asm volatile("" : "+v"(tid)); asm volatile("" : "+s"(bid), "+s"(G), "+s"(z));
      unsigned char* ws = args.ws + z; float* out = args.out + z;
      c.lds = (LAS unsigned char*)lds_raw; c.tid = tid; c.lane = tid & 63; c.wave = __builtin_amdgcn_readfirstlane(tid >> 6);
      c.G = G; c.bid = bid; c.z = z; c.ws = ws; c.out = out; }
    int L, k;
    if (ph < 13) { L = 0; k = ph; } else if (ph < 24) { L = 1; k = ph - 13; } else if (ph < 37) { L = 2; k = ph - 24; } else if (ph < 48) { L = 3; k = ph - 37; } else { L = 4; k = 0; }
    int type;
    if (L == 4) type = T_FINAL;
    else if ((L & 1) == 0) type = k;
    else type = (k <= 4) ? k : (k == 5 ? T_RET : (k == 6 ? T_RETPOST : k + 2));
    const bool even = (L & 1) == 0; const int j = L >> 1;
    const bool is_gemm = (type == T_GU_A || type == T_DOWN_A || type == T_WIN || type == T_WOUT || type == T_GU_B || type == T_DOWN_B);
    if (is_gemm) {
      pg8::Gemm g; pg8::EpiRT E;
      bf16_t* XB = (bf16_t*)(c.ws + WS_XB); bf16_t* F = (bf16_t*)(c.ws + WS_F); bf16_t* H = (bf16_t*)(c.ws + WS_H);
      const float* RINV = (const float*)(c.ws + WS_RINV);
      g.M = M_TOK;
      if (type == T_GU_A || type == T_GU_B) { g.A = XB; g.Bt = (const bf16_t*)(c.ws + (type == T_GU_A ? WS_WGU0 : WS_WGU1)); g.N = 2 * DFF; g.K = DM; g.lda = DM; g.ldb = DM; E.mode = 2; E.O = H; E.ldc = DFF; E.rs = RINV; }
      else if (type == T_DOWN_A || type == T_DOWN_B) { g.A = H; g.Bt = (const bf16_t*)(c.ws + (type == T_DOWN_A ? WS_WD0 : WS_WD1)); g.N = DM; g.K = DFF; g.lda = DFF; g.ldb = DFF; E.mode = 0; E.O = F; E.ldc = DM; E.rs = RINV; }
      else if (type == T_WIN) { const int NIN = even ? EVEN_IN : ODD_IN; g.A = XB; g.Bt = (const bf16_t*)(c.ws + WS_WIN); g.N = NIN; g.K = DM; g.lda = DM; g.ldb = DM; E.mode = 1; E.O = (bf16_t*)(c.ws + (even ? WS_ZEVEN : WS_ZODD)); E.ldc = NIN; E.rs = RINV; }
      else { if (even) { g.A = (const bf16_t*)(c.ws + WS_MIXE); g.K = DM; g.lda = DM; g.ldb = DM; } else { g.A = (const bf16_t*)(c.ws + WS_ZODD) + 4096; g.K = 2048; g.lda = ODD_IN; g.ldb = 2048; }
        g.Bt = (const bf16_t*)(c.ws + WS_WOUT); g.N = DM; E.mode = 0; E.O = F; E.ldc = DM; E.rs = RINV; }
      pg8::StaticOrder S; S.init(M_TOK, g.N, c.G, c.bid);
      pg8::gemm_phase(c.lds, g, S, E);
      if ((DUP_MASK >> type) & 1) pg8::gemm_phase(c.lds, g, S, E);
    } else if (type == T_CONV || type == T_ROW1 || type == T_ROW3 || type == T_FINAL) {
      const float* xin = c.out; const bf16_t* F = (const bf16_t*)(c.ws + WS_F); const float* gain = nullptr; float coef = 0.5f;
      if (type == T_CONV) {
        convert_layer(c, args, L);
        if ((DUP_MASK >> T_CONV) & 1) convert_layer(c, args, L);
        if (L == 0) { xin = args.in[c.z + IN_X]; F = nullptr; } else gain = args.in[c.z + IN_NORMS] + (size_t)(L - 1) * 6 * DM + 5 * DM;
      } else if (type == T_ROW1) gain = args.in[c.z + IN_NORMS] + (size_t)L * 6 * DM + 1 * DM;
      else if (type == T_ROW3) { gain = args.in[c.z + IN_NORMS] + (size_t)L * 6 * DM + 3 * DM; coef = 1.0f; }
      else gain = args.in[c.z + IN_NORMS] + (size_t)3 * 6 * DM + 5 * DM;
      rowpass(c, xin, F, gain, coef);
    } else if (type == T_PREP) {
      rwkv_prep(c, args, j);
      if ((DUP_MASK >> T_PREP) & 1) rwkv_prep(c, args, j);
    } else if (type == T_SCAN) {
      for (int u = c.bid; u < 256; u += c.G) { const int x = u & 7, slot = u >> 3; rwkv_scan_item(c, (x * 8 + (slot >> 2)) * 4 + (slot & 3)); }
    } else if (type == T_MIX) {
      attn_phase(c, args, j, L, (unsigned*)(c.ws + WS_CTL) + 64 * j);
    } else if (type == T_POST) {
      rwkv_post(c, args, j);
    } else if (type == T_RET) {
      for (int u = c.bid; u < 256; u += c.G) { const int x = u & 7, slot = u >> 3; retention_unit(c, x * 4 + (slot >> 3), slot & 7); }
    } else if (type == T_RETPOST) {
      retention_post(c);
    }
    if (ph + 1 < hi) { if (ph == lo) grid.sync(); else xcd_barrier(xbar); }
  }
}
constexpr int N_PHASES = 13 + 11 + 13 + 11 + 1;

extern "C" void kernel_launch(void* const* d_in, const int* in_sizes, int n_in, void* d_out, int out_size, void* d_ws, size_t ws_size, hipStream_t stream) {
  static int grid = 0;
  if (grid == 0) {
    if (n_in != 18 || out_size != M_TOK * DM || ws_size < WS_END) { fprintf(stderr, "kernel_launch: unexpected shapes (n_in %d, out %d, ws %zu, need %zu)\n", n_in, out_size, ws_size, (size_t)WS_END); grid = -1; return; }
    int dev = 0, cus = 0, per_cu = 0;
    hipGetDevice(&dev); hipDeviceGetAttribute(&cus, hipDeviceAttributeMultiprocessorCount, dev);
    if (hipFuncSetAttribute((const void*)fwd_megakernel, hipFuncAttributeMaxDynamicSharedMemorySize, LDS_BYTES) != hipSuccess) { fprintf(stderr, "kernel_launch: hipFuncSetAttribute failed\n"); grid = -1; return; }
    if (hipOccupancyMaxActiveBlocksPerMultiprocessor(&per_cu, (const void*)fwd_megakernel, NTHR, LDS_BYTES) != hipSuccess || per_cu < 1) { fprintf(stderr, "kernel_launch: occupancy query gives %d\n", per_cu); per_cu = 1; }
    (void)hipGetLastError();
    grid = cus * per_cu;
    if (grid > 256) grid = 256;
  }
  if (grid < 0) return;
  hipMemsetAsync((char*)d_ws + WS_CTL, 0, CTL_BYTES, stream);
  Args a{};
  for (int i = 0; i < 18; ++i) a.in[i] = (const float*)d_in[i];
  a.out = (float*)d_out; a.ws = (unsigned char*)d_ws;
#if MK_PER_PHASE
  for (int p = 0; p < N_PHASES; ++p) { a.ph_lo = p; a.ph_hi = p + 1; hipLaunchKernelGGL(fwd_megakernel, dim3(grid), dim3(NTHR), LDS_BYTES, stream, a); }
#else
  a.ph_lo = 0; a.ph_hi = N_PHASES;
  void* kargs[] = {&a};
  hipError_t e = hipLaunchCooperativeKernel((const void*)fwd_megakernel, dim3(grid), dim3(NTHR), kargs, LDS_BYTES, stream);
  if (e != hipSuccess) fprintf(stderr, "cooperative launch failed: %s (grid %d)\n", hipGetErrorString(e), grid);
#endif
}
```

Before: 10.45 ms.

## Relayout retention projections, keep residual in bf16, merge RWKV post into mix phase

Several changes land together. The odd-layer input projection now writes Q/K, V and gate into per-head, per-slice contiguous layouts, so retention units read them with unit strides. The residual stream between rowpasses is kept only in a bf16 buffer, and fp32 output is written only at the final phase. The RWKV post step is folded into the attention phase, removing one grid-wide phase per even layer. Retention and attention work is pulled dynamically from per-XCD queues with stealing across XCDs, and several __syncthreads are replaced by an LDS-only barrier. Keeping the residual in bf16 between sub-layers adds rounding error to the residual path.

```diff
diff --git a/kernel.hip b/kernel.hip
--- a/kernel.hip
+++ b/kernel.hip
@@ -34,13 +34,13 @@
 constexpr size_t WS_LORA = 51 * MiB + 512 * 1024;
 constexpr size_t WS_VFIRST = 52 * MiB;
 constexpr size_t WS_TMP = 84 * MiB;
-constexpr size_t WS_XB = WS_TMP, WS_F = WS_TMP + 64 * MiB;
+constexpr size_t WS_XB = 596 * MiB, WS_F = WS_TMP + 64 * MiB;
 constexpr size_t WS_BIG = 212 * MiB;
 constexpr size_t WS_H = WS_BIG, WS_ZODD = WS_BIG, WS_MIXE = WS_BIG + 112 * MiB, WS_ZEVEN = WS_BIG + 176 * MiB;
 constexpr size_t WS_RW = WS_TMP;
 constexpr size_t RW_STRIDE = (size_t)M_TOK * 512;
 constexpr size_t WS_YB = WS_TMP;
-constexpr size_t WS_END = 596 * MiB;
+constexpr size_t WS_END = 660 * MiB;
 
 constexpr int LDS_MAIN = 131072, LDS_BYTES = LDS_MAIN + 256;
 
@@ -64,9 +64,12 @@
 DI s16x4 tr_read(const LAS unsigned char* p) { return __builtin_bit_cast(s16x4, __builtin_amdgcn_ds_read_tr16_b64_v4i16((LAS v4i16_t*)p)); }
 DI bf16x8 comb8(s16x4 lo, s16x4 hi) { return __builtin_shufflevector(lo, hi, 0, 1, 2, 3, 4, 5, 6, 7); }
 template <int CTRL> DI float dppf(float v) { return __builtin_bit_cast(float, __builtin_amdgcn_update_dpp(0, __builtin_bit_cast(int, v), CTRL, 0xF, 0xF, true)); }
+DI void lds_barrier() { asm volatile("s_waitcnt lgkmcnt(0)" ::: "memory"); __builtin_amdgcn_s_barrier(); asm volatile("" ::: "memory"); }
 DI float row16_sum(float v) {
   v += dppf<0xB1>(v); v += dppf<0x4E>(v); v += dppf<0x141>(v); v += dppf<0x140>(v); return v;
 }
+
+__device__ __forceinline__ unsigned xb_xcc_id() { return (unsigned)__builtin_amdgcn_s_getreg((3 << 11) | 20) & 0xFu; }
 
 namespace pg8 {
 constexpr int BM = 256, BK = 64, HALF = 128, HTB = HALF * BK * 2, STAGE_BYTES = 8 * HTB, NXCD = 8, WGM = 8;
@@ -125,7 +128,24 @@
   static constexpr bool PERM = true;
   int mode; bf16_t* O; int ldc; const float* rs;
   DI void operator()(const f32x4 (&acc)[2][2][4][2], const Unit& u, int wr, int wc, int fr, int fq) const {
-    if (mode == 2) { Epi<2> e{O, ldc, rs}; e(acc, u, wr, wc, fr, fq); }
+    if (mode == 3) {
+      const int row0 = u.pm * BM + wr * 64 + fr;
+#pragma unroll
+      for (int ai = 0; ai < 2; ++ai)
+#pragma unroll
+        for (int m = 0; m < 4; ++m) {
+          const int row = row0 + ai * HALF + m * 16; const float r = rs[row]; const int b = row >> 12, t = row & 4095;
+#pragma unroll
+          for (int bj = 0; bj < 2; ++bj) { const int cw = wc * 32 + 8 * fq + bj * HALF; size_t off;
+            if (u.pn < 8) off = (size_t)(u.pn >> 2) * 33554432u + ((size_t)((b * 4 + (u.pn & 3)) * 4096 + t)) * 256 + cw;
+            else if (u.pn < 16) { const int e = ((u.pn - 8) & 1) * 256 + cw; off = (size_t)67108864u + ((size_t)(((b * 4 + ((u.pn - 8) >> 1)) * 8 + (e >> 6)) * 4096 + t)) * 64 + (e & 63); }
+            else off = (size_t)134217728u + (size_t)row * 2048 + (u.pn - 16) * 256 + cw;
+            f32x4 v0 = acc[ai][bj][m][0] * r, v1 = acc[ai][bj][m][1] * r;
+            u32x4 w; w.x = cvtpk(v0[0], v0[1]); w.y = cvtpk(v0[2], v0[3]); w.z = cvtpk(v1[0], v1[1]); w.w = cvtpk(v1[2], v1[3]);
+            *(u32x4*)(O + off) = w; }
+        }
+    }
+    else if (mode == 2) { Epi<2> e{O, ldc, rs}; e(acc, u, wr, wc, fr, fq); }
     else if (mode == 1) { Epi<1> e{O, ldc, rs}; e(acc, u, wr, wc, fr, fq); }
     else { Epi<0> e{O, ldc, rs}; e(acc, u, wr, wc, fr, fq); }
   }
@@ -284,39 +304,45 @@
   }
 }
 
-DI void rowpass(const Ctx& c, const float* xin, const bf16_t* F, const float* gain, float coef) {
+DI f32x4 bf4_to_f(const u32x2 w) { return (f32x4){__uint_as_float(w.x << 16), __uint_as_float(w.x & 0xffff0000u), __uint_as_float(w.y << 16), __uint_as_float(w.y & 0xffff0000u)}; }
+DI void rowpass(const Ctx& c, const float* xin, float* xout, const bf16_t* F, const float* gain, float coef) {
   const int gw = c.bid * NWAVES + c.wave, NGW = c.G * NWAVES;
   bf16_t* XB = (bf16_t*)(c.ws + WS_XB); float* RINV = (float*)(c.ws + WS_RINV);
   f32x4 gv[4];
   if (F) {
 #pragma unroll
-    for (int j = 0; j < 4; ++j) gv[j] = *(const f32x4*)(gain + 256 * j + 4 * c.lane);
-  }
+    for (int j = 0; j < 4; ++j) gv[j] = *(const f32x4*)(gain + 256 * j + 4 * c.lane) * coef;
+  }
+#pragma unroll 2
   for (int row = gw; row < M_TOK; row += NGW) {
-    const f32x4* xr = (const f32x4*)(xin + (size_t)row * DM) + c.lane;
     f32x4 v[4];
-#pragma unroll
-    for (int j = 0; j < 4; ++j) v[j] = xr[64 * j];
+    u32x2* xb = (u32x2*)(XB + (size_t)row * DM) + c.lane;
+    if (xin) { const f32x4* xr = (const f32x4*)(xin + (size_t)row * DM) + c.lane;
+#pragma unroll
+      for (int j = 0; j < 4; ++j) v[j] = xr[64 * j]; }
+    else {
+#pragma unroll
+      for (int j = 0; j < 4; ++j) v[j] = bf4_to_f(xb[64 * j]); }
     if (F) {
       const u32x2* fr = (const u32x2*)(F + (size_t)row * DM) + c.lane;
       f32x4 f[4]; float ss = 0.f;
 #pragma unroll
-      for (int j = 0; j < 4; ++j) { const u32x2 w = fr[64 * j];
-        f[j] = (f32x4){__uint_as_float(w.x << 16), __uint_as_float(w.x & 0xffff0000u), __uint_as_float(w.y << 16), __uint_as_float(w.y & 0xffff0000u)};
-        ss += (f[j].x * f[j].x + f[j].y * f[j].y) + (f[j].z * f[j].z + f[j].w * f[j].w); }
-      const float r = coef * __builtin_amdgcn_rsqf(wave_sum(ss) * (1.f / DM) + NORM_EPS);
+      for (int j = 0; j < 4; ++j) { f[j] = bf4_to_f(fr[64 * j]); ss += (f[j].x * f[j].x + f[j].y * f[j].y) + (f[j].z * f[j].z + f[j].w * f[j].w); }
+      const float r = __builtin_amdgcn_rsqf(wave_sum(ss) * (1.f / DM) + NORM_EPS);
 #pragma unroll
       for (int j = 0; j < 4; ++j) v[j] = v[j] + f[j] * gv[j] * r;
     }
-    float s2 = 0.f;
-#pragma unroll
-    for (int j = 0; j < 4; ++j) s2 += (v[j].x * v[j].x + v[j].y * v[j].y) + (v[j].z * v[j].z + v[j].w * v[j].w);
-    s2 = wave_sum(s2);
-    f32x4* xo = (f32x4*)(c.out + (size_t)row * DM) + c.lane;
-    u32x2* xb = (u32x2*)(XB + (size_t)row * DM) + c.lane;
-#pragma unroll
-    for (int j = 0; j < 4; ++j) { xo[64 * j] = v[j]; u32x2 w; w.x = cvtpk(v[j].x, v[j].y); w.y = cvtpk(v[j].z, v[j].w); xb[64 * j] = w; }
-    if (c.lane == 0) RINV[row] = __builtin_amdgcn_rsqf(s2 * (1.f / DM) + NORM_EPS);
+    if (xout) { f32x4* xo = (f32x4*)(xout + (size_t)row * DM) + c.lane;
+#pragma unroll
+      for (int j = 0; j < 4; ++j) xo[64 * j] = v[j]; }
+    else {
+      float s2 = 0.f;
+#pragma unroll
+      for (int j = 0; j < 4; ++j) { u32x2 w; w.x = cvtpk(v[j].x, v[j].y); w.y = cvtpk(v[j].z, v[j].w); xb[64 * j] = w;
+        const f32x4 q = bf4_to_f(w); s2 += (q.x * q.x + q.y * q.y) + (q.z * q.z + q.w * q.w); }
+      s2 = wave_sum(s2);
+      if (c.lane == 0) RINV[row] = __builtin_amdgcn_rsqf(s2 * (1.f / DM) + NORM_EPS);
+    }
   }
 }
 
@@ -506,7 +532,7 @@
       }
       yb[c4 * 16 + row] = yk0; yb[(16 + c4) * 16 + row] = yk1;
     }
-    __syncthreads();
+    lds_barrier();
     if (tid < 256) { const int s = tid >> 3, r2 = (tid & 7) * 2; const float y0 = yb[s * 16 + r2], y1 = yb[s * 16 + r2 + 1];
       *(unsigned*)(MIX + (tokbase + ch * 32 + s) * 1024 + 512 + h * 64 + qtr * 16 + r2) = cvtpk(y0, y1); }
   }
@@ -592,7 +618,7 @@
         }
     }
     if (has_next) stash((kt + 1) & 1);
-    __syncthreads();
+    lds_barrier();
   }
   float inv[2];
 #pragma unroll
@@ -618,16 +644,17 @@
   const float d1 = wave_sum(lv[c.lane] * lv[64 + c.lane]), d2 = wave_sum(lv[128 + c.lane] * lv[192 + c.lane]);
   const float lam = __expf(d1) - __expf(d2) + lam_init;
   LAS int* qw = (LAS int*)(c.lds + LDS_MAIN + 64);
-  const int x = c.bid & 7;
-  unsigned* cnt = counter + x;
-  for (;;) {
-    __syncthreads();
-    if (c.tid == 0) *qw = (int)atomicAdd(cnt, 1u);
-    __syncthreads();
-    const int item = *qw;
-    if (item >= 128) break;
-    const int c2 = 31 - (item & 31), bh = x * 4 + (item >> 5);
-    attn_unit(c, a, j, bh >> 2, bh & 3, c2, lam, lam_init);
+  const int x = (int)(xb_xcc_id() & 7u);
+  for (int qi = 0; qi < 8; ++qi) { const int q = (x + qi) & 7;
+    for (;;) {
+      __syncthreads();
+      if (c.tid == 0) *qw = (int)atomicAdd(counter + q, 1u);
+      __syncthreads();
+      const int item = *qw;
+      if (item >= 128) break;
+      const int c2 = 31 - (item & 31), bh = q * 4 + (item >> 5);
+      attn_unit(c, a, j, bh >> 2, bh & 3, c2, lam, lam_init);
+    }
   }
 }
 
@@ -649,7 +676,8 @@
 
 DI void retention_unit(const Ctx& c, int bh, int slice) {
   const int b = bh >> 2, h = bh & 3;
-  const bf16_t* Z = (const bf16_t*)(c.ws + WS_ZODD) + (size_t)b * SEQ * ODD_IN;
+  const bf16_t* Zq = (const bf16_t*)(c.ws + WS_ZODD) + (size_t)bh * SEQ * 256;
+  const bf16_t* Zv = (const bf16_t*)(c.ws + WS_ZODD) + 67108864u + (size_t)(bh * 8 + slice) * SEQ * 64;
   bf16_t* YB = (bf16_t*)(c.ws + WS_YB) + (size_t)b * SEQ * 2048 + h * 512 + slice * 64;
   const int tid = c.tid, lane = c.lane, wave = c.wave, l15 = lane & 15, quad = lane >> 4, q_ = l15 >> 2, p_ = l15 & 3;
   constexpr int RQ = 528, RV = 144;
@@ -664,14 +692,13 @@
     for (int nt = 0; nt < 4; ++nt) st[mt][nt] = (f32x4){0.f, 0.f, 0.f, 0.f};
   u32x4 pq[4], pk[4], pv;
   const int prow = tid >> 5, pc = tid & 31;
-  const bf16_t* qsrc = Z + (size_t)prow * ODD_IN + h * 256 + pc * 8;
+  const bf16_t* qsrc = Zq + (size_t)tid * 8;
   const int vrow = tid >> 3, vc = tid & 7;
-  const bf16_t* vsrc = Z + (size_t)vrow * ODD_IN + 2048 + h * 512 + slice * 64 + vc * 8;
+  const bf16_t* vsrc = Zv + (size_t)tid * 8;
   auto issue = [&](int ch) {
-    const size_t off = (size_t)ch * 64 * ODD_IN;
-#pragma unroll
-    for (int i = 0; i < 4; ++i) { pq[i] = *(const u32x4*)(qsrc + off + (size_t)(16 * i) * ODD_IN); pk[i] = *(const u32x4*)(qsrc + off + (size_t)(16 * i) * ODD_IN + 1024); }
-    pv = *(const u32x4*)(vsrc + off);
+#pragma unroll
+    for (int i = 0; i < 4; ++i) { pq[i] = *(const u32x4*)(qsrc + (size_t)ch * 16384 + i * 4096); pk[i] = *(const u32x4*)(qsrc + 33554432u + (size_t)ch * 16384 + i * 4096); }
+    pv = *(const u32x4*)(vsrc + (size_t)ch * 4096);
   };
   auto stash = [&]() {
 #pragma unroll
@@ -701,7 +728,7 @@
         u32x4 w; w.x = cvtpk(f[0] * kd, f[1] * kd); w.y = cvtpk(f[2] * kd, f[3] * kd); w.z = cvtpk(f[4] * kd, f[5] * kd); w.w = cvtpk(f[6] * kd, f[7] * kd);
         *(LAS u32x4*)(Vdi + vrow * RV + vc * 16) = w; }
     }
-    __syncthreads();
+    lds_barrier();
     {
       const int et = wave >> 1;
 #pragma unroll
@@ -730,14 +757,14 @@
 #pragma unroll
           for (int nt = 0; nt < 4; ++nt) st[mt][nt] = MFMA16(kf, vd[nt], st[mt][nt]); } }
     }
-    __syncthreads();
+    lds_barrier();
 #pragma unroll
     for (int mt = 0; mt < 2; ++mt)
 #pragma unroll
       for (int nt = 0; nt < 4; ++nt) { u32x2 w; w.x = cvtpk(st[mt][nt][0], st[mt][nt][1]); w.y = cvtpk(st[mt][nt][2], st[mt][nt][3]);
         *(LAS u32x2*)(Si + (16 * nt + l15) * RQ + (32 * wave + 16 * mt + 4 * quad) * 2) = w; }
     if (ch + 1 < 64) stash();
-    __syncthreads();
+    lds_barrier();
   }
 }
 
@@ -748,7 +775,7 @@
   for (int p = gw; p < M_TOK * 4; p += NGW) {
     const int t = p >> 2, h = p & 3;
     const bf16x8 y8 = *(const bf16x8*)(YB + (size_t)t * 2048 + h * 512 + c.lane * 8);
-    bf16_t* gp = Z + (size_t)t * ODD_IN + 4096 + h * 512 + c.lane * 8;
+    bf16_t* gp = Z + 134217728u + (size_t)t * 2048 + h * 512 + c.lane * 8;
     const bf16x8 g8 = *(const bf16x8*)gp;
     float y[8], g[8]; unpack8(y8, y); unpack8(g8, g);
     float ss = 0.f;
@@ -772,7 +799,6 @@
 #define XB_SPIN_CAP (1u << 18)
 __device__ __forceinline__ unsigned xb_ld(unsigned* p)              { return __hip_atomic_load(p, __ATOMIC_RELAXED, __HIP_MEMORY_SCOPE_AGENT); }
 __device__ __forceinline__ unsigned xb_add(unsigned* p, unsigned v) { return __hip_atomic_fetch_add(p, v, __ATOMIC_RELAXED, __HIP_MEMORY_SCOPE_AGENT); }
-__device__ __forceinline__ unsigned xb_xcc_id() { return (unsigned)__builtin_amdgcn_s_getreg((3 << 11) | 20) & 0xFu; }
 #define XB_SPIN(cond, bar) do { unsigned _sp = 0; while (cond) { __builtin_amdgcn_s_sleep(1); \
     if ((++_sp & 255u) == 0u) { if (xb_ld(&(bar)[XB_TMO])) break; if (_sp > XB_SPIN_CAP) { atomicAdd(&(bar)[XB_TMO], 1u); break; } } } } while (0)
 struct XcdBarrier { unsigned* bar; unsigned x; volatile LAS unsigned* st; };
@@ -842,10 +868,10 @@
       c.lds = (LAS unsigned char*)lds_raw; c.tid = tid; c.lane = tid & 63; c.wave = __builtin_amdgcn_readfirstlane(tid >> 6);
       c.G = G; c.bid = bid; c.z = z; c.ws = ws; c.out = out; }
     int L, k;
-    if (ph < 13) { L = 0; k = ph; } else if (ph < 24) { L = 1; k = ph - 13; } else if (ph < 37) { L = 2; k = ph - 24; } else if (ph < 48) { L = 3; k = ph - 37; } else { L = 4; k = 0; }
+    if (ph < 12) { L = 0; k = ph; } else if (ph < 23) { L = 1; k = ph - 12; } else if (ph < 35) { L = 2; k = ph - 23; } else if (ph < 46) { L = 3; k = ph - 35; } else { L = 4; k = 0; }
     int type;
     if (L == 4) type = T_FINAL;
-    else if ((L & 1) == 0) type = k;
+    else if ((L & 1) == 0) type = (k <= T_MIX) ? k : k + 1;
     else type = (k <= 4) ? k : (k == 5 ? T_RET : (k == 6 ? T_RETPOST : k + 2));
     const bool even = (L & 1) == 0; const int j = L >> 1;
     const bool is_gemm = (type == T_GU_A || type == T_DOWN_A || type == T_WIN || type == T_WOUT || type == T_GU_B || type == T_DOWN_B);
@@ -856,22 +882,21 @@
       g.M = M_TOK;
       if (type == T_GU_A || type == T_GU_B) { g.A = XB; g.Bt = (const bf16_t*)(c.ws + (type == T_GU_A ? WS_WGU0 : WS_WGU1)); g.N = 2 * DFF; g.K = DM; g.lda = DM; g.ldb = DM; E.mode = 2; E.O = H; E.ldc = DFF; E.rs = RINV; }
       else if (type == T_DOWN_A || type == T_DOWN_B) { g.A = H; g.Bt = (const bf16_t*)(c.ws + (type == T_DOWN_A ? WS_WD0 : WS_WD1)); g.N = DM; g.K = DFF; g.lda = DFF; g.ldb = DFF; E.mode = 0; E.O = F; E.ldc = DM; E.rs = RINV; }
-      else if (type == T_WIN) { const int NIN = even ? EVEN_IN : ODD_IN; g.A = XB; g.Bt = (const bf16_t*)(c.ws + WS_WIN); g.N = NIN; g.K = DM; g.lda = DM; g.ldb = DM; E.mode = 1; E.O = (bf16_t*)(c.ws + (even ? WS_ZEVEN : WS_ZODD)); E.ldc = NIN; E.rs = RINV; }
-      else { if (even) { g.A = (const bf16_t*)(c.ws + WS_MIXE); g.K = DM; g.lda = DM; g.ldb = DM; } else { g.A = (const bf16_t*)(c.ws + WS_ZODD) + 4096; g.K = 2048; g.lda = ODD_IN; g.ldb = 2048; }
+      else if (type == T_WIN) { const int NIN = even ? EVEN_IN : ODD_IN; g.A = XB; g.Bt = (const bf16_t*)(c.ws + WS_WIN); g.N = NIN; g.K = DM; g.lda = DM; g.ldb = DM; E.mode = even ? 1 : 3; E.O = (bf16_t*)(c.ws + (even ? WS_ZEVEN : WS_ZODD)); E.ldc = NIN; E.rs = RINV; }
+      else { if (even) { g.A = (const bf16_t*)(c.ws + WS_MIXE); g.K = DM; g.lda = DM; g.ldb = DM; } else { g.A = (const bf16_t*)(c.ws + WS_ZODD) + 134217728u; g.K = 2048; g.lda = 2048; g.ldb = 2048; }
         g.Bt = (const bf16_t*)(c.ws + WS_WOUT); g.N = DM; E.mode = 0; E.O = F; E.ldc = DM; E.rs = RINV; }
       pg8::StaticOrder S; S.init(M_TOK, g.N, c.G, c.bid);
       pg8::gemm_phase(c.lds, g, S, E);
       if ((DUP_MASK >> type) & 1) pg8::gemm_phase(c.lds, g, S, E);
     } else if (type == T_CONV || type == T_ROW1 || type == T_ROW3 || type == T_FINAL) {
-      const float* xin = c.out; const bf16_t* F = (const bf16_t*)(c.ws + WS_F); const float* gain = nullptr; float coef = 0.5f;
+      const float* xin = nullptr; float* xout = nullptr; const bf16_t* F = (const bf16_t*)(c.ws + WS_F); const float* gain = nullptr; float coef = 0.5f;
       if (type == T_CONV) {
         convert_layer(c, args, L);
-        if ((DUP_MASK >> T_CONV) & 1) convert_layer(c, args, L);
         if (L == 0) { xin = args.in[c.z + IN_X]; F = nullptr; } else gain = args.in[c.z + IN_NORMS] + (size_t)(L - 1) * 6 * DM + 5 * DM;
       } else if (type == T_ROW1) gain = args.in[c.z + IN_NORMS] + (size_t)L * 6 * DM + 1 * DM;
       else if (type == T_ROW3) { gain = args.in[c.z + IN_NORMS] + (size_t)L * 6 * DM + 3 * DM; coef = 1.0f; }
-      else gain = args.in[c.z + IN_NORMS] + (size_t)3 * 6 * DM + 5 * DM;
-      rowpass(c, xin, F, gain, coef);
+      else { gain = args.in[c.z + IN_NORMS] + (size_t)3 * 6 * DM + 5 * DM; xout = c.out; }
+      rowpass(c, xin, xout, F, gain, coef);
     } else if (type == T_PREP) {
       rwkv_prep(c, args, j);
       if ((DUP_MASK >> T_PREP) & 1) rwkv_prep(c, args, j);
@@ -879,17 +904,21 @@
       for (int u = c.bid; u < 256; u += c.G) { const int x = u & 7, slot = u >> 3; rwkv_scan_item(c, (x * 8 + (slot >> 2)) * 4 + (slot & 3)); }
     } else if (type == T_MIX) {
       attn_phase(c, args, j, L, (unsigned*)(c.ws + WS_CTL) + 64 * j);
+      rwkv_post(c, args, j);
     } else if (type == T_POST) {
-      rwkv_post(c, args, j);
     } else if (type == T_RET) {
-      for (int u = c.bid; u < 256; u += c.G) { const int x = u & 7, slot = u >> 3; retention_unit(c, x * 4 + (slot >> 3), slot & 7); }
+      { unsigned* cnt0 = (unsigned*)(c.ws + WS_CTL) + 128 + 64 * j; const int x = (int)(xb_xcc_id() & 7u);
+        LAS int* qw = (LAS int*)(c.lds + LDS_MAIN + 64);
+        for (int qi = 0; qi < 8; ++qi) { const int q = (x + qi) & 7;
+          for (;;) { __syncthreads(); if (c.tid == 0) *qw = (int)atomicAdd(cnt0 + q, 1u); __syncthreads();
+            const int slot = *qw; if (slot >= 32) break; retention_unit(c, q * 4 + (slot >> 3), slot & 7); } } }
     } else if (type == T_RETPOST) {
       retention_post(c);
     }
     if (ph + 1 < hi) { if (ph == lo) grid.sync(); else xcd_barrier(xbar); }
   }
 }
-constexpr int N_PHASES = 13 + 11 + 13 + 11 + 1;
+constexpr int N_PHASES = 12 + 11 + 12 + 11 + 1;
 
 extern "C" void kernel_launch(void* const* d_in, const int* in_sizes, int n_in, void* d_out, int out_size, void* d_ws, size_t ws_size, hipStream_t stream) {
   static int grid = 0;
```

Measured after the change: 10.10 ms. -3.4%, faster.
